# Performance work log

Hardware: AMD Instinct MI355X
Metric: run time of the kernel (lower is better)

The kernel has to match this reference:

```python
"""Two-layer hybrid streaming encoder trunk: one inference step for two request groups sharing weights.

Layer 0 (even): sandwich-normed parallel token mixer = multi-scale retention (RET_H heads, chunk-causal,
chunkwise recurrent with CHUNK=64) + forgetting attention (FOX_H heads, per-frame causal), both fed by one
combined input projection and merged by one output projection; then sandwich-normed memory cross-attention
(X_H heads over MEM_LEN memory tokens); then sandwich-normed squared-ReLU MLP.
Layer 1 (odd): S5 diagonal complex state-space layer (S5_G groups of 16 channels, each with S5_P complex
states, ZOH discretisation, associative scan) + GLU; then memory cross-attention; then squared-ReLU MLP.

Inputs: x_prompt (BATCH,SEQ,D_MODEL); x_sample (DEC_BATCH,DEC_SEQ,D_MODEL);
 cache_ret_state (N_EVEN,DEC_BATCH,RET_H,RET_D,RET_D); cache_fox_k / cache_fox_v (N_EVEN,DEC_BATCH,PAST_LEN,FOX_H,FOX_D);
 cache_fox_logf (N_EVEN,DEC_BATCH,PAST_LEN,FOX_H); state_s5_re / state_s5_im (N_ODD,DEC_BATCH,S5_G,S5_P);
 cache_mem_k / cache_mem_v (DEPTH,DEC_BATCH,MEM_LEN,X_H,X_D); mem_prompt (BATCH,MEM_LEN,D_MODEL); weights.
Returns the tuple:
 y_prompt (BATCH,SEQ,D_MODEL), y_sample (DEC_BATCH,DEC_SEQ,D_MODEL),
 ret_state_prompt (N_EVEN,BATCH,RET_H,RET_D,RET_D), ret_state_sample (N_EVEN,DEC_BATCH,RET_H,RET_D,RET_D),
 fox_k_prompt, fox_v_prompt (N_EVEN,BATCH,SEQ,FOX_H,FOX_D), fox_logf_prompt (N_EVEN,BATCH,SEQ,FOX_H),
 fox_k_sample, fox_v_sample (N_EVEN,DEC_BATCH,DEC_SEQ,FOX_H,FOX_D), fox_logf_sample (N_EVEN,DEC_BATCH,DEC_SEQ,FOX_H),
 s5_re_prompt, s5_im_prompt (N_ODD,BATCH,S5_G,S5_P), s5_re_sample, s5_im_sample (N_ODD,DEC_BATCH,S5_G,S5_P),
 mem_k_prompt, mem_v_prompt (DEPTH,BATCH,MEM_LEN,X_H,X_D).
"""
import numpy as np
import jax
import jax.numpy as jnp
from jax import lax

D_MODEL = 1024
BATCH = 8
SEQ = 8192
DEPTH = 2
DEC_BATCH = 8
DEC_SEQ = 32
PAST_LEN = 4096

CHUNK = 64
Q_BLOCK = 128
N_EVEN = (DEPTH + 1) // 2
N_ODD = DEPTH // 2
RET_H = 4
RET_D = 128
RET_W = RET_H * RET_D
ROPE_BASE = 10000.0
FOX_H = 8
FOX_D = 64
FOX_W = FOX_H * FOX_D
AB_IN = 4 * RET_W + 3 * FOX_W + FOX_H
AB_OUT = RET_W + FOX_W
S5_GROUP = 16
S5_G = D_MODEL // S5_GROUP
S5_P = 64
DT_MIN = 1e-3
DT_MAX = 1e-1
MEM_LEN = 256
X_H = 4
X_D = D_MODEL // X_H
D_FF = 4 * D_MODEL
EPS = 1e-6
NEG_INF = -1e30
F32 = jnp.float32


def _rmsnorm(x, w):
    xf = x.astype(F32)
    y = xf * lax.rsqrt(jnp.mean(xf * xf, axis=-1, keepdims=True) + EPS)
    return y * w.astype(F32)


def _rotary(x, pos):
    half = x.shape[-1] // 2
    inv = ROPE_BASE ** (-jnp.arange(half, dtype=F32) / half)
    ang = pos.astype(F32)[:, None] * inv[None, :]
    cos = jnp.cos(ang)[None, :, None, :]
    sin = jnp.sin(ang)[None, :, None, :]
    xf = x.astype(F32)
    x1, x2 = xf[..., :half], xf[..., half:]
    return jnp.concatenate([x1 * cos - x2 * sin, x2 * cos + x1 * sin], axis=-1)


def _head_groupnorm(o, w):
    mu = jnp.mean(o, axis=-1, keepdims=True)
    var = jnp.mean(jnp.square(o - mu), axis=-1, keepdims=True)
    return (o - mu) * lax.rsqrt(var + EPS) * w.astype(F32)


def _retention(q, k, v, s0, chunk):
    '''Chunk-causal multi-scale retention: weight gamma_h^|t-s| for every s in chunks up to t's chunk.
    q,k,v (B,T,H,d) float32; s0 (B,H,d,d) state before the first frame; returns (B,T,H,d), final state.'''
    B, T, H, d = q.shape
    n = T // chunk
    qc = q.reshape(B, n, chunk, H, d)
    kc = k.reshape(B, n, chunk, H, d)
    vc = v.reshape(B, n, chunk, H, d)
    lg = jnp.log(1.0 - 2.0 ** (-5.0 - jnp.arange(H, dtype=F32)))
    idx = jnp.arange(chunk, dtype=F32)
    dec_in = jnp.exp(lg[:, None, None] * jnp.abs(idx[:, None] - idx[None, :]))
    w_q = jnp.exp(lg[None, :] * (idx[:, None] + 1.0))
    w_k = jnp.exp(lg[None, :] * (chunk - 1.0 - idx[:, None]))
    scores = jnp.einsum('bnihd,bnjhd->bnhij', qc, kc) * dec_in
    intra = jnp.einsum('bnhij,bnjhe->bnihe', scores, vc)
    kv = jnp.einsum('bnjhd,bnjhe->nbhde', kc * w_k[:, :, None], vc)
    decay_chunk = jnp.exp(lg * chunk)[None, :, None, None]

    def step(s, kv_c):
        return s * decay_chunk + kv_c, s

    s_fin, s_before = lax.scan(step, s0, kv)
    inter = jnp.einsum('bnihd,nbhde->bnihe', qc * w_q[:, :, None], s_before)
    return (intra + inter).reshape(B, T, H, d), s_fin


def _fox_attend(q, k, v, cq, ck, qpos, kpos):
    s = jnp.einsum('bqhd,bkhd->bhqk', q, k).astype(F32) * (FOX_D ** -0.5)
    s = s + jnp.swapaxes(cq, 1, 2)[..., :, None] - jnp.swapaxes(ck, 1, 2)[..., None, :]
    s = jnp.where(kpos[None, :] <= qpos[:, None], s, NEG_INF)
    p = jax.nn.softmax(s, axis=-1)
    return jnp.einsum('bhqk,bkhd->bqhd', p.astype(v.dtype), v)


def _fox_prompt(q, k, v, logf):
    B, T, H, Dh = q.shape
    c = jnp.cumsum(logf, axis=1)
    kpos = jnp.arange(T)

    def block(i):
        start = i * Q_BLOCK
        qb = lax.dynamic_slice_in_dim(q, start, Q_BLOCK, axis=1)
        cb = lax.dynamic_slice_in_dim(c, start, Q_BLOCK, axis=1)
        return _fox_attend(qb, k, v, cb, c, start + jnp.arange(Q_BLOCK), kpos)

    out = lax.map(block, jnp.arange(T // Q_BLOCK))
    return jnp.moveaxis(out, 0, 1).reshape(B, T, H, Dh)


def _fox_sample(q, k, v, logf, k_past, v_past, logf_past):
    L = q.shape[1]
    P = k_past.shape[1]
    k_all = jnp.concatenate([k_past.astype(k.dtype), k], axis=1)
    v_all = jnp.concatenate([v_past.astype(v.dtype), v], axis=1)
    c = jnp.cumsum(jnp.concatenate([logf_past.astype(F32), logf], axis=1), axis=1)
    return _fox_attend(q, k_all, v_all, c[:, P:], c, P + jnp.arange(L), jnp.arange(P + L))


def _ab_mixer(h, pos, p, e, st):
    B, T, _ = h.shape
    z = h @ p['w_in_ab'][e]
    splits = [RET_W, 2 * RET_W, 3 * RET_W, 4 * RET_W,
              4 * RET_W + FOX_W, 4 * RET_W + 2 * FOX_W, 4 * RET_W + 3 * FOX_W]
    rq, rk, rv, rg, fq, fk, fv, fl = jnp.split(z, splits, axis=-1)
    rq = _rotary(rq.reshape(B, T, RET_H, RET_D), pos)
    rk = _rotary(rk.reshape(B, T, RET_H, RET_D), pos) * (RET_D ** -0.5)
    rv = rv.reshape(B, T, RET_H, RET_D).astype(F32)
    if st is None:
        s0 = jnp.zeros((B, RET_H, RET_D, RET_D), F32)
        blk = CHUNK
    else:
        s0 = st['ret'][e].astype(F32)
        blk = T
    ro, s_new = _retention(rq, rk, rv, s0, blk)
    ro = _head_groupnorm(ro, p['ret_gn_w'][e]).reshape(B, T, RET_W) * jax.nn.silu(rg.astype(F32))
    fq = fq.reshape(B, T, FOX_H, FOX_D)
    fk = fk.reshape(B, T, FOX_H, FOX_D)
    fv = fv.reshape(B, T, FOX_H, FOX_D)
    logf = jax.nn.log_sigmoid(fl.astype(F32) + p['b_fox_f'][e].astype(F32))
    if st is None:
        fo = _fox_prompt(fq, fk, fv, logf)
    else:
        fo = _fox_sample(fq, fk, fv, logf, st['fox_k'][e], st['fox_v'][e], st['fox_logf'][e])
    mixed = jnp.concatenate([ro.astype(h.dtype), fo.reshape(B, T, FOX_W).astype(h.dtype)], axis=-1)
    return mixed @ p['w_out_ab'][e], (s_new, fk, fv, logf)


def _s5_discretize(lam_re, lam_im, log_dt, b_re, b_im):
    lam_re = lam_re.astype(F32)
    lam_im = lam_im.astype(F32)
    dt = jnp.exp(log_dt.astype(F32))[:, None]
    mag = jnp.exp(lam_re * dt)
    a_re = mag * jnp.cos(lam_im * dt)
    a_im = mag * jnp.sin(lam_im * dt)
    den = lam_re * lam_re + lam_im * lam_im
    num_re = a_re - 1.0
    f_re = (num_re * lam_re + a_im * lam_im) / den
    f_im = (a_im * lam_re - num_re * lam_im) / den
    b_re = b_re.astype(F32)
    b_im = b_im.astype(F32)
    bb_re = f_re[..., None] * b_re - f_im[..., None] * b_im
    bb_im = f_re[..., None] * b_im + f_im[..., None] * b_re
    return a_re, a_im, bb_re, bb_im


def _s5_combine(e1, e2):
    a1r, a1i, b1r, b1i = e1
    a2r, a2i, b2r, b2i = e2
    return (a2r * a1r - a2i * a1i, a2r * a1i + a2i * a1r,
            a2r * b1r - a2i * b1i + b2r, a2r * b1i + a2i * b1r + b2i)


def _s5_mixer(h, p, o, st):
    B, T, _ = h.shape
    u = (h @ p['w_in_c'][o]).astype(F32).reshape(B, T, S5_G, S5_GROUP)
    a_re, a_im, bb_re, bb_im = _s5_discretize(p['s5_lambda_re'][o], p['s5_lambda_im'][o],
                                              p['s5_log_dt'][o], p['s5_b_re'][o], p['s5_b_im'][o])
    bu_re = jnp.einsum('gpc,btgc->btgp', bb_re, u)
    bu_im = jnp.einsum('gpc,btgc->btgp', bb_im, u)
    if st is not None:
        x0_re = st['s5_re'][o].astype(F32)
        x0_im = st['s5_im'][o].astype(F32)
        bu_re = bu_re.at[:, 0].add(a_re * x0_re - a_im * x0_im)
        bu_im = bu_im.at[:, 0].add(a_re * x0_im + a_im * x0_re)
    A_re = jnp.broadcast_to(a_re, bu_re.shape)
    A_im = jnp.broadcast_to(a_im, bu_im.shape)
    _, _, xr, xi = lax.associative_scan(_s5_combine, (A_re, A_im, bu_re, bu_im), axis=1)
    c_re = p['s5_c_re'][o].astype(F32)
    c_im = p['s5_c_im'][o].astype(F32)
    y = (jnp.einsum('gcp,btgp->btgc', c_re, xr) - jnp.einsum('gcp,btgp->btgc', c_im, xi)
         + p['s5_d'][o].astype(F32) * u)
    y = y.reshape(B, T, D_MODEL).astype(h.dtype)
    g = y @ p['w_glu'][o]
    out = g[..., :D_MODEL] * jax.nn.sigmoid(g[..., D_MODEL:])
    return out, (xr[:, -1], xi[:, -1])


def _memory_kv(mem, norm_w, w_k, w_v):
    B, M, _ = mem.shape
    m = _rmsnorm(mem, norm_w).astype(mem.dtype)
    return (m @ w_k).reshape(B, M, X_H, X_D), (m @ w_v).reshape(B, M, X_H, X_D)


def _cross_attn(h, mk, mv, w_q, w_o):
    B, T, _ = h.shape
    q = (h @ w_q).reshape(B, T, X_H, X_D)
    s = jnp.einsum('bthd,bmhd->bhtm', q, mk.astype(q.dtype)).astype(F32) * (X_D ** -0.5)
    pr = jax.nn.softmax(s, axis=-1)
    o = jnp.einsum('bhtm,bmhd->bthd', pr.astype(h.dtype), mv.astype(h.dtype))
    return o.reshape(B, T, D_MODEL) @ w_o


def _sq_relu_mlp(h, w_up, w_down):
    return jnp.square(jax.nn.relu(h @ w_up)) @ w_down


def _run_group(x, pos, p, mem=None, st=None):
    '''mem given: first-chunk group (no history); st given: later-chunk group reading caches.'''
    dt = x.dtype
    new = {'ret': [], 'fox_k': [], 'fox_v': [], 'fox_logf': [], 's5_re': [], 's5_im': [],
           'mem_k': [], 'mem_v': []}
    for layer in range(DEPTH):
        g = p['norm_w'][layer]
        h = _rmsnorm(x, g[0]).astype(dt)
        if layer % 2 == 0:
            mix, (s_ret, fk, fv, flf) = _ab_mixer(h, pos, p, layer // 2, st)
            new['ret'].append(s_ret)
            new['fox_k'].append(fk)
            new['fox_v'].append(fv)
            new['fox_logf'].append(flf)
        else:
            mix, (sr, si) = _s5_mixer(h, p, layer // 2, st)
            new['s5_re'].append(sr)
            new['s5_im'].append(si)
        x = x + _rmsnorm(mix, g[1]).astype(dt)
        h = _rmsnorm(x, g[2]).astype(dt)
        if st is None:
            mk, mv = _memory_kv(mem, p['mem_norm_w'][layer], p['w_xk'][layer], p['w_xv'][layer])
            new['mem_k'].append(mk)
            new['mem_v'].append(mv)
        else:
            mk, mv = st['mem_k'][layer], st['mem_v'][layer]
        x = x + _rmsnorm(_cross_attn(h, mk, mv, p['w_xq'][layer], p['w_xo'][layer]), g[3]).astype(dt)
        h = _rmsnorm(x, g[4]).astype(dt)
        x = x + _rmsnorm(_sq_relu_mlp(h, p['w_up'][layer], p['w_down'][layer]), g[5]).astype(dt)
    return x, new


def setup_inputs(seed: int = 0) -> dict:
    key = jax.random.key(seed)
    ks = jax.random.split(key, 40)

    def nrm(i, shape, scale=1.0):
        return jax.random.normal(ks[i], shape, F32) * scale

    n = jnp.arange(S5_P, dtype=F32)
    return {
        'x_prompt': nrm(0, (BATCH, SEQ, D_MODEL)),
        'x_sample': nrm(1, (DEC_BATCH, DEC_SEQ, D_MODEL)),
        'cache_ret_state': nrm(2, (N_EVEN, DEC_BATCH, RET_H, RET_D, RET_D), 0.5),
        'cache_fox_k': nrm(3, (N_EVEN, DEC_BATCH, PAST_LEN, FOX_H, FOX_D)),
        'cache_fox_v': nrm(4, (N_EVEN, DEC_BATCH, PAST_LEN, FOX_H, FOX_D)),
        'cache_fox_logf': jax.nn.log_sigmoid(2.5 + nrm(5, (N_EVEN, DEC_BATCH, PAST_LEN, FOX_H))),
        'state_s5_re': nrm(6, (N_ODD, DEC_BATCH, S5_G, S5_P), 0.1),
        'state_s5_im': nrm(7, (N_ODD, DEC_BATCH, S5_G, S5_P), 0.1),
        'cache_mem_k': nrm(8, (DEPTH, DEC_BATCH, MEM_LEN, X_H, X_D)),
        'cache_mem_v': nrm(9, (DEPTH, DEC_BATCH, MEM_LEN, X_H, X_D)),
        'mem_prompt': nrm(10, (BATCH, MEM_LEN, D_MODEL)),
        'norm_w': 1.0 + nrm(11, (DEPTH, 6, D_MODEL), 0.05),
        'w_in_ab': nrm(12, (N_EVEN, D_MODEL, AB_IN), D_MODEL ** -0.5),
        'b_fox_f': jax.random.uniform(ks[13], (N_EVEN, FOX_H), F32, 1.0, 4.0),
        'ret_gn_w': 1.0 + nrm(14, (N_EVEN, RET_H, RET_D), 0.05),
        'w_out_ab': nrm(15, (N_EVEN, AB_OUT, D_MODEL), AB_OUT ** -0.5),
        'w_in_c': nrm(16, (N_ODD, D_MODEL, D_MODEL), D_MODEL ** -0.5),
        's5_lambda_re': -0.5 + nrm(17, (N_ODD, S5_G, S5_P), 0.01),
        's5_lambda_im': jnp.pi * n + nrm(18, (N_ODD, S5_G, S5_P), 0.01),
        's5_log_dt': jax.random.uniform(ks[19], (N_ODD, S5_G), F32, float(np.log(DT_MIN)), float(np.log(DT_MAX))),
        's5_b_re': nrm(20, (N_ODD, S5_G, S5_P, S5_GROUP), (2.0 * S5_GROUP) ** -0.5),
        's5_b_im': nrm(21, (N_ODD, S5_G, S5_P, S5_GROUP), (2.0 * S5_GROUP) ** -0.5),
        's5_c_re': nrm(22, (N_ODD, S5_G, S5_GROUP, S5_P), (2.0 * S5_P) ** -0.5),
        's5_c_im': nrm(23, (N_ODD, S5_G, S5_GROUP, S5_P), (2.0 * S5_P) ** -0.5),
        's5_d': nrm(24, (N_ODD, S5_G, S5_GROUP)),
        'w_glu': nrm(25, (N_ODD, D_MODEL, 2 * D_MODEL), D_MODEL ** -0.5),
        'mem_norm_w': 1.0 + nrm(26, (DEPTH, D_MODEL), 0.05),
        'w_xq': nrm(27, (DEPTH, D_MODEL, D_MODEL), D_MODEL ** -0.5),
        'w_xk': nrm(28, (DEPTH, D_MODEL, D_MODEL), D_MODEL ** -0.5),
        'w_xv': nrm(29, (DEPTH, D_MODEL, D_MODEL), D_MODEL ** -0.5),
        'w_xo': nrm(30, (DEPTH, D_MODEL, D_MODEL), D_MODEL ** -0.5),
        'w_up': nrm(31, (DEPTH, D_MODEL, D_FF), D_MODEL ** -0.5),
        'w_down': nrm(32, (DEPTH, D_FF, D_MODEL), D_FF ** -0.5),
    }


def reference(x_prompt, x_sample, cache_ret_state, cache_fox_k, cache_fox_v, cache_fox_logf,
              state_s5_re, state_s5_im, cache_mem_k, cache_mem_v, mem_prompt,
              norm_w, w_in_ab, b_fox_f, ret_gn_w, w_out_ab, w_in_c,
              s5_lambda_re, s5_lambda_im, s5_log_dt, s5_b_re, s5_b_im, s5_c_re, s5_c_im, s5_d, w_glu,
              mem_norm_w, w_xq, w_xk, w_xv, w_xo, w_up, w_down):
    p = {'norm_w': norm_w, 'w_in_ab': w_in_ab, 'b_fox_f': b_fox_f, 'ret_gn_w': ret_gn_w,
         'w_out_ab': w_out_ab, 'w_in_c': w_in_c, 's5_lambda_re': s5_lambda_re,
         's5_lambda_im': s5_lambda_im, 's5_log_dt': s5_log_dt, 's5_b_re': s5_b_re, 's5_b_im': s5_b_im,
         's5_c_re': s5_c_re, 's5_c_im': s5_c_im, 's5_d': s5_d, 'w_glu': w_glu,
         'mem_norm_w': mem_norm_w, 'w_xq': w_xq, 'w_xk': w_xk, 'w_xv': w_xv, 'w_xo': w_xo,
         'w_up': w_up, 'w_down': w_down}
    st = {'ret': cache_ret_state, 'fox_k': cache_fox_k, 'fox_v': cache_fox_v,
          'fox_logf': cache_fox_logf, 's5_re': state_s5_re, 's5_im': state_s5_im,
          'mem_k': cache_mem_k, 'mem_v': cache_mem_v}
    pos_prompt = jnp.arange(x_prompt.shape[1])
    pos_sample = cache_fox_k.shape[2] + jnp.arange(x_sample.shape[1])
    y_prompt, np_ = _run_group(x_prompt, pos_prompt, p, mem=mem_prompt)
    y_sample, ns_ = _run_group(x_sample, pos_sample, p, st=st)
    return (y_prompt, y_sample,
            jnp.stack(np_['ret']), jnp.stack(ns_['ret']),
            jnp.stack(np_['fox_k']), jnp.stack(np_['fox_v']), jnp.stack(np_['fox_logf']),
            jnp.stack(ns_['fox_k']), jnp.stack(ns_['fox_v']), jnp.stack(ns_['fox_logf']),
            jnp.stack(np_['s5_re']), jnp.stack(np_['s5_im']),
            jnp.stack(ns_['s5_re']), jnp.stack(ns_['s5_im']),
            jnp.stack(np_['mem_k']), jnp.stack(np_['mem_v']))
```

## Files before the change

### kernel.hip

```cpp
#include <hip/hip_runtime.h>
#include <hip/hip_cooperative_groups.h>
#include <cstdio>
#include <cstdint>
namespace cg = cooperative_groups;
namespace pg8 {
#define PG8_LAS __attribute__((address_space(3)))
typedef unsigned short bf16_t;
typedef short bf16x8 __attribute__((ext_vector_type(8)));
typedef float f32x4 __attribute__((ext_vector_type(4)));
typedef unsigned u32x4 __attribute__((ext_vector_type(4)));
constexpr int BM = 256, BK = 64, HALF = 128, HTB = HALF * BK * 2  , STAGE_BYTES = 8 * HTB, NXCD = 8, WGM = 8;

__host__ __device__ __forceinline__ int lds_byte(int r, int c) { const int st = (r >> 4) * 2 + (c >> 5), rr = r & 15, cc = c & 31, ob = rr * 64 + cc * 2; return st * 1024 + (ob ^ (((ob >> 9) & 1) << 5)); }
__host__ __device__ __forceinline__ void stage_rc(int b, int& R, int& C) { const int st = b / 1024, sb = b % 1024, swz = sb ^ (((sb >> 9) & 1) << 5); R = (st >> 1) * 16 + swz / 64; C = (st & 1) * 32 + (swz % 64) / 2; }
__host__ __device__ __forceinline__ int perm32(int rho) { const int n = rho >> 4, i = rho & 15; return 8 * (i >> 2) + 4 * n + (i & 3); }

struct Unit { int pm, pn; };
struct Gemm { const bf16_t* A; const bf16_t* Bt; int M, N, K; };

struct StaticOrder {
    int nM, nN, nwg, G, c;
    __host__ __device__ void init(int M, int N, int G_, int c_) { nM = M / BM; nN = N / BM; nwg = nM * nN; G = G_; c = c_; }
    __host__ __device__ bool next(int i, Unit& u) const {
        const long L = (long)i * G + c; if (L >= nwg) return false;
        int wgid = (int)L; { const int q = nwg / NXCD, r = nwg % NXCD, xcd = wgid % NXCD, off = wgid / NXCD; wgid = (xcd < r ? xcd * (q + 1) : r * (q + 1) + (xcd - r) * q) + off; }
        const int nig = WGM * nN, gid = wgid / nig, fm = gid * WGM, gsz = (nM - fm) < WGM ? (nM - fm) : WGM;
        u.pm = fm + ((wgid % nig) % gsz); u.pn = (wgid % nig) / gsz; return true;
    }
    __device__ __forceinline__ void a_ready(const Unit&) const {}
    __device__ __forceinline__ void done(const Unit&) const {}
};

template <class Epi, class Sched, bool ALIGN_EPI = false, bool SP2 = false>
__device__ __forceinline__ void gemm_phase(PG8_LAS unsigned char* lds, const Gemm g, const Sched& S, const Epi& E) {
    int tid_l = threadIdx.x; asm volatile("" : "+v"(tid_l)); const int tid = tid_l, wid = __builtin_amdgcn_readfirstlane(tid >> 6), lane = tid & 63, wr = wid >> 2, wc = wid & 3, fr = lane & 15, fq = lane >> 4;
    const int K = g.K, nt = K / BK;
    unsigned voffA[2], voffB[2];
#pragma unroll
    for (int i = 0; i < 2; ++i) { int R, C; stage_rc(tid * 16 + i * 8192, R, C); const int Rb = Epi::PERM ? ((R & ~31) + perm32(R & 31)) : R;
        voffA[i] = (unsigned)(R * K + C) * 2u; voffB[i] = (unsigned)(Rb * K + C) * 2u; }
    const size_t kstep = (size_t)(BK * 2);
    const size_t hstep = (size_t)HALF * K * 2;
    const size_t tstep = 2 * hstep;
    const unsigned ldsw = (unsigned)wid * 1024u;
    const int aoff = lds_byte(wr * 64 + fr, fq * 8), boff = lds_byte(wc * 32 + fr, fq * 8);
#define PG8_SA(b, h) (((b) * 2 + (h)) * HTB)
#define PG8_SB(b, h) ((4 + (b) * 2 + (h)) * HTB)
#define PG8_STAGE(bufoff, gbase, voff) do { _Pragma("unroll") for (int _i = 0; _i < 2; ++_i) \
        __builtin_amdgcn_global_load_lds((const unsigned*)((const char*)(gbase) + (voff)[_i]), (PG8_LAS unsigned*)(lds + (bufoff) + ldsw + _i * 8192), 16, 0, 0); } while (0)
#define PG8_LDA(dst, b, h) do { _Pragma("unroll") for (int m = 0; m < 4; ++m) _Pragma("unroll") for (int k = 0; k < 2; ++k) dst[m][k] = *(const PG8_LAS bf16x8*)(lds + PG8_SA(b, h) + aoff + m * 2048 + k * 1024); } while (0)
#define PG8_LDB(dst, b, h) do { _Pragma("unroll") for (int n = 0; n < 2; ++n) _Pragma("unroll") for (int k = 0; k < 2; ++k) dst[n][k] = *(const PG8_LAS bf16x8*)(lds + PG8_SB(b, h) + boff + n * 2048 + k * 1024); } while (0)
#define PG8_MMA(ai, bj, At, Bt) do { __builtin_amdgcn_s_setprio(1); _Pragma("unroll") for (int m = 0; m < 4; ++m) _Pragma("unroll") for (int n = 0; n < 2; ++n) _Pragma("unroll") for (int k = 0; k < 2; ++k) \
        acc[ai][bj][m][n] = __builtin_amdgcn_mfma_f32_16x16x32_bf16(Bt[n][k], At[m][k], acc[ai][bj][m][n], 0, 0, 0); __builtin_amdgcn_s_setprio(0); } while (0)
#define PG8_WAIT_V(n) asm volatile("s_waitcnt vmcnt(" #n ")" ::: "memory")
#define PG8_WAIT_L(n) asm volatile("s_waitcnt lgkmcnt(" #n ")" ::: "memory")
#define PG8_BAR __builtin_amdgcn_s_barrier()
#define PG8_SCHED __builtin_amdgcn_sched_barrier(0)
    Unit cur, nxt; int ui = 0;
    if (!S.next(0, cur)) return;
    f32x4 acc[2][2][4][2];
#pragma unroll
    for (int a = 0; a < 2; ++a)
#pragma unroll
        for (int b = 0; b < 2; ++b)
#pragma unroll
            for (int m = 0; m < 4; ++m)
#pragma unroll
                for (int n = 0; n < 2; ++n) acc[a][b][m][n] = (f32x4){0.f, 0.f, 0.f, 0.f};
    bf16x8 At[4][2], B0[2][2], B1[2][2];
    const char* cA = (const char*)g.A + (size_t)cur.pm * tstep; const char* cB = (const char*)g.Bt + (size_t)cur.pn * tstep;
    S.a_ready(cur);
    if constexpr (SP2) {
        PG8_STAGE(PG8_SB(0, 0), cB, voffB); PG8_STAGE(PG8_SB(0, 1), cB + hstep, voffB); PG8_STAGE(PG8_SA(0, 0), cA, voffA); PG8_STAGE(PG8_SA(0, 1), cA + hstep, voffA);
        if (wr == 1) PG8_BAR;
        PG8_WAIT_V(2); PG8_BAR;
        PG8_STAGE(PG8_SB(1, 0), cB + kstep, voffB); PG8_STAGE(PG8_SA(1, 0), cA + kstep, voffA); PG8_STAGE(PG8_SB(1, 1), cB + hstep + kstep, voffB);
        PG8_WAIT_V(6); PG8_BAR;
    } else {
        PG8_STAGE(PG8_SB(0, 0), cB, voffB); PG8_STAGE(PG8_SA(0, 0), cA, voffA); PG8_STAGE(PG8_SB(0, 1), cB + hstep, voffB); PG8_STAGE(PG8_SA(0, 1), cA + hstep, voffA);
        if (wr == 1) PG8_BAR;
        PG8_WAIT_V(4); PG8_BAR;
        PG8_STAGE(PG8_SB(1, 0), cB + kstep, voffB); PG8_STAGE(PG8_SA(1, 0), cA + kstep, voffA); PG8_STAGE(PG8_SB(1, 1), cB + hstep + kstep, voffB);
        PG8_WAIT_V(6); PG8_BAR;
    }
    for (;;) {
        const bool has_next = S.next(ui + 1, nxt);
        const char* nA = has_next ? (const char*)g.A + (size_t)nxt.pm * tstep : cA; const char* nB = has_next ? (const char*)g.Bt + (size_t)nxt.pn * tstep : cB;
        for (int t = 0; t < nt; t += 2) {
            const bool last = (t == nt - 2);
            const char* a1 = cA + (size_t)(t + 1) * kstep;
            const char* a2 = last ? nA : cA + (size_t)(t + 2) * kstep; const char* b2 = last ? nB : cB + (size_t)(t + 2) * kstep;
            const char* a3 = a2 + kstep; const char* b3 = b2 + kstep;
            if (last && has_next) S.a_ready(nxt);
            if constexpr (SP2) {
            PG8_LDB(B0, 0, 0); PG8_LDB(B1, 0, 1); PG8_SCHED; PG8_LDA(At, 0, 0); PG8_STAGE(PG8_SA(1, 1), a1 + hstep, voffA);
            PG8_WAIT_V(8); PG8_WAIT_L(0); PG8_BAR; PG8_MMA(0, 0, At, B0); PG8_MMA(0, 1, At, B1); PG8_BAR; PG8_SCHED;
            PG8_LDA(At, 0, 1); PG8_STAGE(PG8_SB(0, 0), b2, voffB); PG8_STAGE(PG8_SB(0, 1), b2 + hstep, voffB); PG8_STAGE(PG8_SA(0, 0), a2, voffA);
            PG8_WAIT_V(8); PG8_WAIT_L(0); PG8_BAR; PG8_MMA(1, 0, At, B0); PG8_MMA(1, 1, At, B1); PG8_BAR; PG8_SCHED;
            PG8_LDB(B0, 1, 0); PG8_LDB(B1, 1, 1); PG8_SCHED; PG8_LDA(At, 1, 0); PG8_STAGE(PG8_SA(0, 1), a2 + hstep, voffA);
            PG8_WAIT_V(8); PG8_WAIT_L(0); PG8_BAR; PG8_MMA(0, 0, At, B0); PG8_MMA(0, 1, At, B1); PG8_BAR; PG8_SCHED;
            PG8_LDA(At, 1, 1); PG8_STAGE(PG8_SB(1, 0), b3, voffB); PG8_STAGE(PG8_SB(1, 1), b3 + hstep, voffB); PG8_STAGE(PG8_SA(1, 0), a3, voffA);
            PG8_WAIT_V(8); PG8_WAIT_L(0); PG8_BAR; PG8_MMA(1, 0, At, B0); PG8_MMA(1, 1, At, B1); PG8_BAR; PG8_SCHED;
            } else {
            PG8_LDB(B0, 0, 0); PG8_SCHED; PG8_LDA(At, 0, 0); PG8_STAGE(PG8_SA(1, 1), a1 + hstep, voffA);
            PG8_WAIT_L(8); PG8_BAR; PG8_WAIT_L(0); PG8_MMA(0, 0, At, B0); PG8_BAR; PG8_SCHED;
            PG8_LDB(B1, 0, 1); PG8_STAGE(PG8_SB(0, 0), b2, voffB);
            PG8_BAR; PG8_WAIT_L(0); PG8_MMA(0, 1, At, B1); PG8_BAR;
            PG8_LDA(At, 0, 1); PG8_STAGE(PG8_SA(0, 0), a2, voffA);
            PG8_BAR; PG8_WAIT_L(0); PG8_MMA(1, 0, At, B0); PG8_BAR; PG8_SCHED;
            PG8_STAGE(PG8_SB(0, 1), b2 + hstep, voffB);
            PG8_WAIT_V(6); PG8_BAR; PG8_MMA(1, 1, At, B1); PG8_BAR;
            PG8_LDB(B0, 1, 0); PG8_SCHED; PG8_LDA(At, 1, 0); PG8_STAGE(PG8_SA(0, 1), a2 + hstep, voffA);
            PG8_WAIT_L(8); PG8_BAR; PG8_WAIT_L(0); PG8_MMA(0, 0, At, B0); PG8_BAR; PG8_SCHED;
            PG8_LDB(B1, 1, 1); PG8_STAGE(PG8_SB(1, 0), b3, voffB);
            PG8_BAR; PG8_WAIT_L(0); PG8_MMA(0, 1, At, B1); PG8_BAR;
            PG8_LDA(At, 1, 1); PG8_STAGE(PG8_SA(1, 0), a3, voffA);
            PG8_BAR; PG8_WAIT_L(0); PG8_MMA(1, 0, At, B0); PG8_BAR; PG8_SCHED;
            PG8_STAGE(PG8_SB(1, 1), b3 + hstep, voffB);
            PG8_WAIT_V(6); PG8_BAR; PG8_MMA(1, 1, At, B1); PG8_BAR;
            }
        }
        if constexpr (ALIGN_EPI) { if (wr == 0) PG8_BAR; }
        if constexpr (!Epi::AFTER_DRAIN) { E(acc, cur, wr, wc, fr, fq); S.done(cur); }
        if (!has_next) break;
#pragma unroll
        for (int a = 0; a < 2; ++a)
#pragma unroll
            for (int b = 0; b < 2; ++b)
#pragma unroll
                for (int m = 0; m < 4; ++m)
#pragma unroll
                    for (int n = 0; n < 2; ++n) acc[a][b][m][n] = (f32x4){0.f, 0.f, 0.f, 0.f};
        cur = nxt; cA = nA; cB = nB; ++ui;
        if constexpr (ALIGN_EPI) { if (wr == 1) PG8_BAR; }
    }
    PG8_WAIT_V(0);
    if constexpr (!ALIGN_EPI) { if (wr == 0) PG8_BAR; }
    PG8_BAR;
    if constexpr (Epi::AFTER_DRAIN) { E.fused(acc, cur, wr, wc, fr, fq, lds, wid, lane); S.done(cur); }
#undef PG8_SA
#undef PG8_SB
#undef PG8_STAGE
#undef PG8_LDA
#undef PG8_LDB
#undef PG8_MMA
#undef PG8_WAIT_V
#undef PG8_WAIT_L
#undef PG8_BAR
#undef PG8_SCHED
}
}
#ifndef REP_FOX
#define REP_FOX 1
#endif
#ifndef REP_PRO
#define REP_PRO 1
#endif
#ifndef REP_RET
#define REP_RET 1
#endif
#ifndef REP_XA
#define REP_XA 1
#endif
#ifndef REP_S5
#define REP_S5 1
#endif

#define LAS __attribute__((address_space(3)))
typedef unsigned short bf16_t;
typedef short bf16x8 __attribute__((ext_vector_type(8)));
typedef short s16x4 __attribute__((ext_vector_type(4)));
typedef float f32x4 __attribute__((ext_vector_type(4)));
typedef float f32x2 __attribute__((ext_vector_type(2)));
typedef float f32x16 __attribute__((ext_vector_type(16)));
typedef unsigned u32x4 __attribute__((ext_vector_type(4)));
typedef unsigned u32x2 __attribute__((ext_vector_type(2)));
typedef __bf16 bf16x2_t __attribute__((ext_vector_type(2)));
using pg8::Unit;

__device__ __forceinline__ unsigned pk2(float lo, float hi) { f32x2 v = {lo, hi}; bf16x2_t b = __builtin_convertvector(v, bf16x2_t); return __builtin_bit_cast(unsigned, b); }
__device__ __forceinline__ float bflo(unsigned w) { return __uint_as_float(w << 16); }
__device__ __forceinline__ float bfhi(unsigned w) { return __uint_as_float(w & 0xffff0000u); }
__device__ __forceinline__ bf16_t f2bf(float f) { return (bf16_t)(pk2(f, 0.f) & 0xffffu); }
__device__ __forceinline__ float ex2(float x) { return __builtin_amdgcn_exp2f(x); }
__device__ __forceinline__ float wave_sum(float v) {
#pragma unroll
    for (int o = 1; o < 64; o <<= 1) v += __shfl_xor(v, o);
    return v;
}
#define LDSBAR() asm volatile("s_waitcnt lgkmcnt(0)" ::: "memory")
#define MFMA32(a, b, c) __builtin_amdgcn_mfma_f32_32x32x16_bf16((a), (b), (c), 0, 0, 0)
#define MFMA16(a, b, c) __builtin_amdgcn_mfma_f32_16x16x32_bf16((a), (b), (c), 0, 0, 0)

constexpr int DM = 1024, RP = 65536, RS = 256, R = RP + RS, T = 8192, TS = 32, PAST = 4096, TKS = PAST + TS;
constexpr float LOG2E = 1.4426950408889634f;
constexpr float EPS = 1e-6f;
constexpr size_t O_Y = 0, O_RSP = (size_t)R * 1024, O_RSS = O_RSP + 524288, O_FKP = O_RSS + 524288, O_FVP = O_FKP + (size_t)RP * 512,
                 O_LFP = O_FVP + (size_t)RP * 512, O_FKS = O_LFP + (size_t)RP * 8, O_FVS = O_FKS + 131072, O_LFS = O_FVS + 131072,
                 O_S5RP = O_LFS + 2048, O_S5IP = O_S5RP + 32768, O_S5RS = O_S5IP + 32768, O_S5IS = O_S5RS + 32768, O_MK = O_S5IS + 32768,
                 O_MV = O_MK + 4194304, O_END = O_MV + 4194304;
constexpr size_t MiB = 1u << 20;
constexpr size_t WS_W = 1 * MiB, WS_ROPE = 65 * MiB, WS_C2P = 69 * MiB, WS_C2S = 71 * MiB, WS_MEMN = 73 * MiB, WS_MEMK = 81 * MiB, WS_MEMVT = 97 * MiB,
                 WS_S5T = 113 * MiB, WS_LE = 114 * MiB, WS_KVS = 118 * MiB, WS_A = 120 * MiB, WS_B = 249 * MiB, WS_C = 763 * MiB, WS_FKS = 892 * MiB,
                 WS_FVTS = 925 * MiB, WS_END = 960 * MiB;
constexpr size_t W_AB = 0, W_OUT = W_AB + 3840 * 1024, W_INC = W_OUT + 1048576, W_GLU = W_INC + 1048576, W_XQ = W_GLU + 2097152, W_XKV = W_XQ + 2097152,
                 W_XO = W_XKV + 4194304, W_UP = W_XO + 2097152, W_DN = W_UP + 8388608, W_ENDE = W_DN + 8388608;
static_assert(W_ENDE * 2 <= 64 * MiB, "weights region");
constexpr size_t B_RQ = 0, B_RK = (size_t)R * 512, B_RG = 2 * (size_t)R * 512, B_FQ = 3 * (size_t)R * 512, B_FK = 4 * (size_t)R * 512, B_KT = 5 * (size_t)R * 512,
                 B_VT = B_KT + (size_t)RP * 512, B_FVT = B_VT + (size_t)RP * 512, B_KTS = B_FVT + (size_t)RP * 512, B_VTS = B_KTS + 131072, B_ENDE = B_VTS + 131072;
static_assert(B_ENDE * 2 <= 514 * MiB, "region B");
constexpr size_t B_X2 = 129 * MiB / 2;
constexpr int LDS_BYTES = 139264;

struct Params {
    const float* in[33];
    float* out;
    unsigned char* ws;
};

template <int ACT  > struct EpiPlain {
    static constexpr bool PERM = true, AFTER_DRAIN = false;
    bf16_t* O; int ldc; float scale;
    __device__ __forceinline__ void operator()(const f32x4 (&acc)[2][2][4][2], const Unit& u, int wr, int wc, int fr, int fq) const {
        asm volatile("" : "+v"(fr), "+v"(fq));
        bf16_t* base = O + (size_t)(u.pm * 256 + wr * 64 + fr) * ldc + u.pn * 256 + wc * 32 + fq * 8;
#pragma unroll
        for (int ai = 0; ai < 2; ++ai)
#pragma unroll
            for (int m = 0; m < 4; ++m) {
                bf16_t* rp = base + (size_t)(ai * 128 + m * 16) * ldc;
#pragma unroll
                for (int bj = 0; bj < 2; ++bj) {
                    f32x4 v0 = acc[ai][bj][m][0], v1 = acc[ai][bj][m][1];
                    if (ACT == 1) { v0.x = fmaxf(v0.x, 0.f); v0.y = fmaxf(v0.y, 0.f); v0.z = fmaxf(v0.z, 0.f); v0.w = fmaxf(v0.w, 0.f); v0 = v0 * v0;
                                    v1.x = fmaxf(v1.x, 0.f); v1.y = fmaxf(v1.y, 0.f); v1.z = fmaxf(v1.z, 0.f); v1.w = fmaxf(v1.w, 0.f); v1 = v1 * v1; }
                    else { v0 = v0 * scale; v1 = v1 * scale; }
                    u32x4 w; w.x = pk2(v0.x, v0.y); w.y = pk2(v0.z, v0.w); w.z = pk2(v1.x, v1.y); w.w = pk2(v1.z, v1.w);
                    *(u32x4*)(rp + bj * 128) = w;
                }
            }
    }
};
struct EpiGlu {
    static constexpr bool PERM = false, AFTER_DRAIN = false;
    bf16_t* O;
    __device__ __forceinline__ void operator()(const f32x4 (&acc)[2][2][4][2], const Unit& u, int wr, int wc, int fr, int fq) const {
        asm volatile("" : "+v"(fr), "+v"(fq));
#pragma unroll
        for (int ai = 0; ai < 2; ++ai)
#pragma unroll
            for (int m = 0; m < 4; ++m) {
                const int row = u.pm * 256 + ai * 128 + wr * 64 + m * 16 + fr;
                bf16_t* rp = O + (size_t)row * 1024 + u.pn * 128 + wc * 32 + fq * 4;
#pragma unroll
                for (int n = 0; n < 2; ++n) {
                    const f32x4 a = acc[ai][0][m][n], g = acc[ai][1][m][n];
                    f32x4 v;
                    v.x = a.x / (1.f + __expf(-g.x)); v.y = a.y / (1.f + __expf(-g.y)); v.z = a.z / (1.f + __expf(-g.z)); v.w = a.w / (1.f + __expf(-g.w));
                    u32x2 w; w.x = pk2(v.x, v.y); w.y = pk2(v.z, v.w);
                    *(u32x2*)(rp + n * 16) = w;
                }
            }
    }
};
struct EpiMemKV {
    static constexpr bool PERM = false, AFTER_DRAIN = false;
    float* oK; float* oV; bf16_t* mk; bf16_t* mvt; int layer;
    __device__ __forceinline__ void operator()(const f32x4 (&acc)[2][2][4][2], const Unit& u, int wr, int wc, int fr, int fq) const {
        asm volatile("" : "+v"(fr), "+v"(fq));
        const bool isv = u.pn >= 4;
#pragma unroll
        for (int ai = 0; ai < 2; ++ai)
#pragma unroll
            for (int m = 0; m < 4; ++m) {
                const int row = u.pm * 256 + ai * 128 + wr * 64 + m * 16 + fr;
                const int b = row >> 8, mm = row & 255;
#pragma unroll
                for (int bj = 0; bj < 2; ++bj)
#pragma unroll
                    for (int n = 0; n < 2; ++n) {
                        const int col = (u.pn & 3) * 256 + bj * 128 + wc * 32 + n * 16 + fq * 4;
                        const f32x4 v = acc[ai][bj][m][n];
                        if (!isv) {
                            *(f32x4*)(oK + ((size_t)layer * 2048 + row) * 1024 + col) = v;
                            u32x2 w; w.x = pk2(v.x, v.y); w.y = pk2(v.z, v.w);
                            *(u32x2*)(mk + ((size_t)(layer * 16 + b) * 256 + mm) * 1024 + col) = w;
                        } else {
                            *(f32x4*)(oV + ((size_t)layer * 2048 + row) * 1024 + col) = v;
                            bf16_t* p = mvt + ((size_t)(layer * 16 + b) * 1024 + col) * 256 + mm;
                            p[0] = f2bf(v.x); p[256] = f2bf(v.y); p[512] = f2bf(v.z); p[768] = f2bf(v.w);
                        }
                    }
            }
    }
};
__device__ __forceinline__ float logsig(float x) { return x >= 0.f ? -log1pf(__expf(-x)) : x - log1pf(__expf(x)); }
struct EpiAB {
    static constexpr bool PERM = false, AFTER_DRAIN = false;
    bf16_t* B;
    bf16_t* fks; bf16_t* fvts;
    float* out; const float* rope; const float* bfox;
    __device__ __forceinline__ void operator()(const f32x4 (&acc)[2][2][4][2], const Unit& u, int wr, int wc, int fr, int fq) const {
        asm volatile("" : "+v"(fr), "+v"(fq));
        switch (u.pn >> 1) {
            case 0: body<0>(acc, u, wr, wc, fr, fq); break; case 1: body<1>(acc, u, wr, wc, fr, fq); break; case 2: body<2>(acc, u, wr, wc, fr, fq); break;
            case 3: body<3>(acc, u, wr, wc, fr, fq); break; case 4: body<4>(acc, u, wr, wc, fr, fq); break; case 5: body<5>(acc, u, wr, wc, fr, fq); break;
            case 6: body<6>(acc, u, wr, wc, fr, fq); break; default: body<7>(acc, u, wr, wc, fr, fq); break;
        }
    }
    template <int sect> __device__ __forceinline__ void body(const f32x4 (&acc)[2][2][4][2], const Unit& u, int wr, int wc, int fr, int fq) const {
        rowgrp<sect, 0, 0>(acc, u, wr, wc, fr, fq); rowgrp<sect, 0, 1>(acc, u, wr, wc, fr, fq); rowgrp<sect, 0, 2>(acc, u, wr, wc, fr, fq); rowgrp<sect, 0, 3>(acc, u, wr, wc, fr, fq);
        rowgrp<sect, 1, 0>(acc, u, wr, wc, fr, fq); rowgrp<sect, 1, 1>(acc, u, wr, wc, fr, fq); rowgrp<sect, 1, 2>(acc, u, wr, wc, fr, fq); rowgrp<sect, 1, 3>(acc, u, wr, wc, fr, fq);
    }
    template <int sect, int ai, int m> __device__ __forceinline__ void rowgrp(const f32x4 (&acc)[2][2][4][2], const Unit& u, int wr, int wc, int fr, int fq) const {
        const int pn = u.pn;
            {
                const int row = u.pm * 256 + ai * 128 + wr * 64 + m * 16 + fr;
                const bool samp = row >= RP;
                const int rr = row - RP;
                const int b = samp ? (rr >> 5) : (row >> 13);
                const int t = samp ? (rr & 31) : (row & 8191);
                const int pos = samp ? PAST + t : t;
#pragma unroll
                for (int bj = 0; bj < 2; ++bj)
#pragma unroll
                    for (int n = 0; n < 2; ++n) {
                        const int sec = (pn & 1) * 256 + bj * 128 + wc * 32 + n * 16 + fq * 4;
                        f32x4 v = acc[ai][bj][m][n];
                        if constexpr (sect <= 1) {
                            const int hd = sec >> 7, w = sec & 127, i0 = w >> 1;
                            const f32x4 cs = *(const f32x4*)(rope + ((size_t)pos * 64 + i0) * 2);
                            f32x4 o;
                            o.x = v.x * cs.x - v.y * cs.y; o.y = v.y * cs.x + v.x * cs.y;
                            o.z = v.z * cs.z - v.w * cs.w; o.w = v.w * cs.z + v.z * cs.w;
                            if constexpr (sect == 0) {
                                u32x2 wv; wv.x = pk2(o.x, o.y); wv.y = pk2(o.z, o.w);
                                *(u32x2*)(B + B_RQ + (size_t)row * 512 + sec) = wv;
                            } else {
                                o = o * 0.08838834764831845f;
                                u32x2 wv; wv.x = pk2(o.x, o.y); wv.y = pk2(o.z, o.w);
                                *(u32x2*)(B + B_RK + (size_t)row * 512 + sec) = wv;
                                const float lg2 = __log2f(1.f - ex2((float)(-5 - hd)));
                                if (!samp) {
                                    const int j = t & 63; const float wk = ex2(lg2 * (float)(63 - j));
                                    bf16_t* p = B + B_KT + ((size_t)((b * 4 + hd) * 128 + (t >> 6)) * 128 + w) * 64 + j;
                                    p[0] = f2bf(o.x * wk); p[64] = f2bf(o.y * wk); p[128] = f2bf(o.z * wk); p[192] = f2bf(o.w * wk);
                                } else {
                                    const float wk = ex2(lg2 * (float)(31 - t));
                                    bf16_t* p = B + B_KTS + ((size_t)(b * 4 + hd) * 128 + w) * 32 + t;
                                    p[0] = f2bf(o.x * wk); p[32] = f2bf(o.y * wk); p[64] = f2bf(o.z * wk); p[96] = f2bf(o.w * wk);
                                }
                            }
                        } else if constexpr (sect == 2) {
                            const int hd = sec >> 7, w = sec & 127;
                            if (!samp) {
                                bf16_t* p = B + B_VT + ((size_t)((b * 4 + hd) * 128 + (t >> 6)) * 128 + w) * 64 + (t & 63);
                                p[0] = f2bf(v.x); p[64] = f2bf(v.y); p[128] = f2bf(v.z); p[192] = f2bf(v.w);
                            } else {
                                bf16_t* p = B + B_VTS + ((size_t)(b * 4 + hd) * 128 + w) * 32 + t;
                                p[0] = f2bf(v.x); p[32] = f2bf(v.y); p[64] = f2bf(v.z); p[96] = f2bf(v.w);
                            }
                        } else if constexpr (sect == 3) {
                            f32x4 o; o.x = v.x / (1.f + __expf(-v.x)); o.y = v.y / (1.f + __expf(-v.y)); o.z = v.z / (1.f + __expf(-v.z)); o.w = v.w / (1.f + __expf(-v.w));
                            u32x2 wv; wv.x = pk2(o.x, o.y); wv.y = pk2(o.z, o.w);
                            *(u32x2*)(B + B_RG + (size_t)row * 512 + sec) = wv;
                        } else if constexpr (sect == 4) {
                            const f32x4 o = v * (0.125f * LOG2E);
                            u32x2 wv; wv.x = pk2(o.x, o.y); wv.y = pk2(o.z, o.w);
                            *(u32x2*)(B + B_FQ + (size_t)row * 512 + sec) = wv;
                        } else if constexpr (sect == 5) {
                            u32x2 wv; wv.x = pk2(v.x, v.y); wv.y = pk2(v.z, v.w);
                            if (!samp) { *(f32x4*)(out + O_FKP + (size_t)row * 512 + sec) = v; *(u32x2*)(B + B_FK + (size_t)row * 512 + sec) = wv; }
                            else { *(f32x4*)(out + O_FKS + (size_t)rr * 512 + sec) = v; *(u32x2*)(fks + ((size_t)b * TKS + PAST + t) * 512 + sec) = wv; }
                        } else if constexpr (sect == 6) {
                            if (!samp) {
                                *(f32x4*)(out + O_FVP + (size_t)row * 512 + sec) = v;
                                bf16_t* p = B + B_FVT + ((size_t)b * 512 + sec) * T + t;
                                p[0] = f2bf(v.x); p[T] = f2bf(v.y); p[2 * T] = f2bf(v.z); p[3 * T] = f2bf(v.w);
                            } else {
                                *(f32x4*)(out + O_FVS + (size_t)rr * 512 + sec) = v;
                                bf16_t* p = fvts + ((size_t)b * 512 + sec) * TKS + PAST + t;
                                p[0] = f2bf(v.x); p[TKS] = f2bf(v.y); p[2 * TKS] = f2bf(v.z); p[3 * TKS] = f2bf(v.w);
                            }
                        } else {
                            if (sec < 8) {
                                const f32x4 bb = *(const f32x4*)(bfox + sec);
                                f32x4 o; o.x = logsig(v.x + bb.x); o.y = logsig(v.y + bb.y); o.z = logsig(v.z + bb.z); o.w = logsig(v.w + bb.w);
                                if (!samp) *(f32x4*)(out + O_LFP + (size_t)row * 8 + sec) = o;
                                else *(f32x4*)(out + O_LFS + (size_t)rr * 8 + sec) = o;
                            }
                        }
                    }
                asm volatile("" ::: "memory");
            }
    }
};

__device__ __forceinline__ void wtrans(const float* __restrict__ src, int K, int Ns, bf16_t* dst, int Nd, int mode, int gtid, int gsz) {
    const int items = Nd * (K >> 3);
    for (int it = gtid; it < items; it += gsz) {
        const int n = it % Nd, k0 = (it / Nd) << 3;
        int col = n; bool z = false;
        if (mode == 1) { if (n < 1024) { const int w = n & 127; col = (n & ~127) + (w >> 1) + 64 * (w & 1); } else if (n >= 3592) z = true; }
        else if (mode == 2) { col = ((n >> 7) & 1) * 1024 + (n >> 8) * 128 + (n & 127); }
        const float* s = src + (size_t)k0 * Ns + (z ? 0 : col);
        float v0 = s[0], v1 = s[(size_t)Ns], v2 = s[2 * (size_t)Ns], v3 = s[3 * (size_t)Ns], v4 = s[4 * (size_t)Ns], v5 = s[5 * (size_t)Ns], v6 = s[6 * (size_t)Ns], v7 = s[7 * (size_t)Ns];
        u32x4 o; o.x = pk2(v0, v1); o.y = pk2(v2, v3); o.z = pk2(v4, v5); o.w = pk2(v6, v7);
        if (z) o = (u32x4){0u, 0u, 0u, 0u};
        *(u32x4*)(dst + (size_t)n * K + k0) = o;
    }
}
__device__ __forceinline__ void ttrans(const float* __restrict__ src, int rows, int C, bf16_t* dst, size_t dpitch, int gtid, int gsz) {
    const int items = C * (rows >> 3);
    for (int it = gtid; it < items; it += gsz) {
        const int c = it % C, r0 = (it / C) << 3;
        const float* s = src + (size_t)r0 * C + c;
        float v0 = s[0], v1 = s[(size_t)C], v2 = s[2 * (size_t)C], v3 = s[3 * (size_t)C], v4 = s[4 * (size_t)C], v5 = s[5 * (size_t)C], v6 = s[6 * (size_t)C], v7 = s[7 * (size_t)C];
        u32x4 o; o.x = pk2(v0, v1); o.y = pk2(v2, v3); o.z = pk2(v4, v5); o.w = pk2(v6, v7);
        *(u32x4*)(dst + (size_t)c * dpitch + r0) = o;
    }
}
__device__ __forceinline__ void cvt8(const float* __restrict__ s, bf16_t* d) {
    const f32x4 a = *(const f32x4*)s, b = *(const f32x4*)(s + 4);
    u32x4 o; o.x = pk2(a.x, a.y); o.y = pk2(a.z, a.w); o.z = pk2(b.x, b.y); o.w = pk2(b.z, b.w);
    *(u32x4*)d = o;
}
__device__ __forceinline__ void norm_row(const float* xr, const float* g, bf16_t* orow, int lane) {
    f32x4 v[4]; float s = 0.f;
#pragma unroll
    for (int j = 0; j < 4; ++j) { v[j] = ((const f32x4*)xr)[lane + 64 * j]; s += (v[j].x * v[j].x + v[j].y * v[j].y) + (v[j].z * v[j].z + v[j].w * v[j].w); }
    const float rstd = rsqrtf(wave_sum(s) * (1.f / 1024.f) + EPS);
#pragma unroll
    for (int j = 0; j < 4; ++j) { const f32x4 gg = ((const f32x4*)g)[lane + 64 * j]; const f32x4 o = v[j] * rstd * gg; u32x2 w; w.x = pk2(o.x, o.y); w.y = pk2(o.z, o.w); ((u32x2*)orow)[lane + 64 * j] = w; }
}
struct RnRow { f32x4 x[4]; u32x2 m[4]; };
__device__ __forceinline__ void rn_load(RnRow& r, const bf16_t* mix, const float* xp, const float* xs, int row, int lane) {
    const float* xr = row < RP ? xp + (size_t)row * 1024 : xs + (size_t)(row - RP) * 1024;
#pragma unroll
    for (int j = 0; j < 4; ++j) { r.x[j] = __builtin_nontemporal_load((const f32x4*)xr + lane + 64 * j); r.m[j] = __builtin_nontemporal_load((const u32x2*)(mix + (size_t)row * 1024) + lane + 64 * j); }
}
__device__ __forceinline__ void rn_proc(const RnRow& r, const float* ga, const float* gb, float* xout, bf16_t* h, int row, int lane) {
    f32x4 xv[4], mv[4]; float s = 0.f;
#pragma unroll
    for (int j = 0; j < 4; ++j) {
        const u32x2 w = r.m[j];
        mv[j] = (f32x4){bflo(w.x), bfhi(w.x), bflo(w.y), bfhi(w.y)};
        s += (mv[j].x * mv[j].x + mv[j].y * mv[j].y) + (mv[j].z * mv[j].z + mv[j].w * mv[j].w);
    }
    const float rm = rsqrtf(wave_sum(s) * (1.f / 1024.f) + EPS);
    float s2 = 0.f;
#pragma unroll
    for (int j = 0; j < 4; ++j) {
        const f32x4 gg = ((const f32x4*)ga)[lane + 64 * j];
        xv[j] = r.x[j] + mv[j] * rm * gg;
        ((f32x4*)(xout + (size_t)row * 1024))[lane + 64 * j] = xv[j];
        s2 += (xv[j].x * xv[j].x + xv[j].y * xv[j].y) + (xv[j].z * xv[j].z + xv[j].w * xv[j].w);
    }
    if (gb) {
        const float rx = rsqrtf(wave_sum(s2) * (1.f / 1024.f) + EPS);
#pragma unroll
        for (int j = 0; j < 4; ++j) { const f32x4 gg = ((const f32x4*)gb)[lane + 64 * j]; const f32x4 o = xv[j] * rx * gg; u32x2 w; w.x = pk2(o.x, o.y); w.y = pk2(o.z, o.w); ((u32x2*)(h + (size_t)row * 1024))[lane + 64 * j] = w; }
    }
}
__device__ __forceinline__ void resnorm_phase(const bf16_t* mix, const float* xp, const float* xs, const float* ga, const float* gb, float* xout, bf16_t* h, int gw, int ngw, int lane) {
    int row = gw * 2;
    if (row >= R) return;
    RnRow a0, a1, b0, b1;
    rn_load(a0, mix, xp, xs, row, lane); rn_load(a1, mix, xp, xs, row + 1, lane);
    for (;;) {
        const int nrow = row + ngw * 2;
        const bool more = nrow < R;
        if (more) { rn_load(b0, mix, xp, xs, nrow, lane); rn_load(b1, mix, xp, xs, nrow + 1, lane); }
        rn_proc(a0, ga, gb, xout, h, row, lane); rn_proc(a1, ga, gb, xout, h, row + 1, lane);
        if (!more) break;
        a0 = b0; a1 = b1; row = nrow;
    }
}

__device__ __forceinline__ float ret_lg2(int h) { return __log2f(1.f - ex2((float)(-5 - h))); }
__device__ __forceinline__ void ret_passA(const Params& P, int wid, int lane) {
    bf16_t* B = (bf16_t*)(P.ws + WS_B);
    bf16_t* KV = (bf16_t*)(P.ws + WS_C);
    bf16_t* KVS = (bf16_t*)(P.ws + WS_KVS);
    const int l32 = lane & 31, hh = lane >> 5;
    const int mt = wid >> 1, nt0 = (wid & 1) * 2;
    for (int u = blockIdx.x; u < 4096 + 32; u += gridDim.x) {
        const bool samp = u >= 4096;
        f32x16 d0 = {}, d1 = {};
        if (!samp) {
            const bf16_t* vt = B + B_VT + (size_t)u * 8192; const bf16_t* kt = B + B_KT + (size_t)u * 8192;
#pragma unroll
            for (int ks = 0; ks < 4; ++ks) {
                const bf16x8 a = *(const bf16x8*)(vt + (32 * mt + l32) * 64 + 16 * ks + 8 * hh);
                const bf16x8 b0 = *(const bf16x8*)(kt + (32 * nt0 + l32) * 64 + 16 * ks + 8 * hh);
                const bf16x8 b1 = *(const bf16x8*)(kt + (32 * nt0 + 32 + l32) * 64 + 16 * ks + 8 * hh);
                d0 = MFMA32(a, b0, d0); d1 = MFMA32(a, b1, d1);
            }
            bf16_t* o = KV + (size_t)u * 16384;
#pragma unroll
            for (int r = 0; r < 16; ++r) { const int e = 32 * mt + (r & 3) + 8 * (r >> 2) + 4 * hh; o[e * 128 + 32 * nt0 + l32] = f2bf(d0[r]); o[e * 128 + 32 * nt0 + 32 + l32] = f2bf(d1[r]); }
        } else {
            const int bh = u - 4096, hd = bh & 3;
            const bf16_t* vt = B + B_VTS + (size_t)bh * 4096; const bf16_t* kt = B + B_KTS + (size_t)bh * 4096;
#pragma unroll
            for (int ks = 0; ks < 2; ++ks) {
                const bf16x8 a = *(const bf16x8*)(vt + (32 * mt + l32) * 32 + 16 * ks + 8 * hh);
                const bf16x8 b0 = *(const bf16x8*)(kt + (32 * nt0 + l32) * 32 + 16 * ks + 8 * hh);
                const bf16x8 b1 = *(const bf16x8*)(kt + (32 * nt0 + 32 + l32) * 32 + 16 * ks + 8 * hh);
                d0 = MFMA32(a, b0, d0); d1 = MFMA32(a, b1, d1);
            }
            const float g32 = ex2(ret_lg2(hd) * 32.f);
            const float* s0 = P.in[2] + (size_t)bh * 16384; float* so = P.out + O_RSS + (size_t)bh * 16384; bf16_t* sb = KVS + (size_t)bh * 16384;
#pragma unroll
            for (int r = 0; r < 16; ++r) {
                const int e = 32 * mt + (r & 3) + 8 * (r >> 2) + 4 * hh;
#pragma unroll
                for (int q = 0; q < 2; ++q) {
                    const int dp = 32 * nt0 + 32 * q + l32, d = (dp >> 1) + 64 * (dp & 1);
                    const float s = s0[d * 128 + e];
                    so[d * 128 + e] = s * g32 + (q ? d1[r] : d0[r]);
                    sb[e * 128 + dp] = f2bf(s);
                }
            }
        }
    }
}
__device__ __forceinline__ void ret_passB(const Params& P, int tid) {
    unsigned* KV = (unsigned*)(P.ws + WS_C);
    for (int i = blockIdx.x * 512 + tid; i < 32 * 8192; i += gridDim.x * 512) {
        const int bh = i >> 13, idx = i & 8191;
        const float dec = ex2(ret_lg2(bh & 3) * 64.f);
        unsigned* p = KV + (size_t)bh * 128 * 8192 + idx;
        float s0 = 0.f, s1 = 0.f;
        for (int n0 = 0; n0 < 128; n0 += 16) {
            unsigned v[16];
#pragma unroll
            for (int k = 0; k < 16; ++k) v[k] = p[(size_t)(n0 + k) * 8192];
#pragma unroll
            for (int k = 0; k < 16; ++k) { p[(size_t)(n0 + k) * 8192] = pk2(s0, s1); s0 = s0 * dec + bflo(v[k]); s1 = s1 * dec + bfhi(v[k]); }
        }
        const int e = idx >> 6, dp = (idx & 63) * 2;
        float* so = P.out + O_RSP + (size_t)bh * 16384;
        so[(dp >> 1) * 128 + e] = s0;
        so[((dp >> 1) + 64) * 128 + e] = s1;
    }
}
template <int L> __device__ __forceinline__ void ret_unitC(const Params& P, LAS float* red, int bh, int n, int wid, int lane) {
    const bf16_t* B = (const bf16_t*)(P.ws + WS_B);
    const int l32 = lane & 31, hh = lane >> 5, hd = bh & 3, b = bh >> 2;
    const int et = wid >> 1, it = wid & 1;
    const bool act = (L == 64) || (it == 0);
    const int row0 = (L == 64) ? (b * T + n * 64) : (RP + b * 32);
    const bf16_t* sbef = (L == 64) ? (const bf16_t*)(P.ws + WS_C) + (size_t)(bh * 128 + n) * 16384 : (const bf16_t*)(P.ws + WS_KVS) + (size_t)bh * 16384;
    const bf16_t* vt = (L == 64) ? B + B_VT + (size_t)(bh * 128 + n) * 8192 : B + B_VTS + (size_t)bh * 4096;
    const float lg2 = ret_lg2(hd);
    const int i = 32 * it + l32;
    f32x16 acc = {};
    float s1 = 0.f, s2 = 0.f;
    if (act) {
        bf16x8 qf[8];
#pragma unroll
        for (int ks = 0; ks < 8; ++ks) qf[ks] = *(const bf16x8*)(B + B_RQ + (size_t)(row0 + i) * 512 + hd * 128 + 16 * ks + 8 * hh);
#pragma unroll
        for (int ks = 0; ks < 8; ++ks) { const bf16x8 a = *(const bf16x8*)(sbef + (32 * et + l32) * 128 + 16 * ks + 8 * hh); acc = MFMA32(a, qf[ks], acc); }
        acc = acc * ex2(lg2 * (float)(i + 1));
#pragma unroll
        for (int jt = 0; jt < L / 32; ++jt) {
            f32x16 sc = {};
#pragma unroll
            for (int ks = 0; ks < 8; ++ks) { const bf16x8 a = *(const bf16x8*)(B + B_RK + (size_t)(row0 + 32 * jt + l32) * 512 + hd * 128 + 16 * ks + 8 * hh); sc = MFMA32(a, qf[ks], sc); }
#pragma unroll
            for (int r = 0; r < 16; ++r) { const int j = 32 * jt + (r & 3) + 8 * (r >> 2) + 4 * hh; const int dd = i > j ? i - j : j - i; sc[r] = sc[r] * ex2(lg2 * (float)dd); }
#pragma unroll
            for (int s = 0; s < 2; ++s) {
                u32x4 pw; pw.x = pk2(sc[8 * s], sc[8 * s + 1]); pw.y = pk2(sc[8 * s + 2], sc[8 * s + 3]); pw.z = pk2(sc[8 * s + 4], sc[8 * s + 5]); pw.w = pk2(sc[8 * s + 6], sc[8 * s + 7]);
                const bf16x8 pf = __builtin_bit_cast(bf16x8, pw);
                const bf16_t* vb = vt + (32 * et + l32) * L + 32 * jt + 16 * s + 4 * hh;
                const u32x2 lo = *(const u32x2*)vb, hi = *(const u32x2*)(vb + 8);
                const u32x4 vw = {lo.x, lo.y, hi.x, hi.y};
                acc = MFMA32(__builtin_bit_cast(bf16x8, vw), pf, acc);
            }
        }
#pragma unroll
        for (int r = 0; r < 16; ++r) { s1 += acc[r]; s2 += acc[r] * acc[r]; }
        s1 += __shfl_xor(s1, 32); s2 += __shfl_xor(s2, 32);
        if (hh == 0) { red[et * 64 + i] = s1; red[256 + et * 64 + i] = s2; }
    }
    __syncthreads();
    if (act) {
        const float t1 = red[i] + red[64 + i] + red[128 + i] + red[192 + i];
        const float t2 = red[256 + i] + red[320 + i] + red[384 + i] + red[448 + i];
        const float mu = t1 * (1.f / 128.f), var = fmaxf(t2 * (1.f / 128.f) - mu * mu, 0.f), rstd = rsqrtf(var + EPS);
        const float* gw = P.in[14] + hd * 128;
        bf16_t* mixed = (bf16_t*)(P.ws + WS_A);
#pragma unroll
        for (int g = 0; g < 4; ++g) {
            const int e = 32 * et + 8 * g + 4 * hh;
            const f32x4 w4 = *(const f32x4*)(gw + e);
            const u32x2 gt = *(const u32x2*)(B + B_RG + (size_t)(row0 + i) * 512 + hd * 128 + e);
            f32x4 o;
            o.x = (acc[4 * g] - mu) * rstd * w4.x * bflo(gt.x); o.y = (acc[4 * g + 1] - mu) * rstd * w4.y * bfhi(gt.x);
            o.z = (acc[4 * g + 2] - mu) * rstd * w4.z * bflo(gt.y); o.w = (acc[4 * g + 3] - mu) * rstd * w4.w * bfhi(gt.y);
            u32x2 w; w.x = pk2(o.x, o.y); w.y = pk2(o.z, o.w);
            *(u32x2*)(mixed + (size_t)(row0 + i) * 1024 + hd * 128 + e) = w;
        }
    }
    __syncthreads();
}

struct FoxUnit { const bf16_t* Q; const bf16_t* K; const bf16_t* VT; const float* c2; bf16_t* O; int vtp, qpos0, nq, ntiles, Tk; };
constexpr int FOX_BUF = 18432, FOX_VOFF = 9216, FOX_COFF = 17920;
__device__ __forceinline__ void fox_unit(LAS unsigned char* lds, const FoxUnit U, int tid, int wid, int lane) {
    const int l32 = lane & 31, hh = lane >> 5;
    const bool active = wid * 32 < U.nq;
    bf16x8 qf[4];
#pragma unroll
    for (int s = 0; s < 4; ++s) qf[s] = active ? *(const bf16x8*)(U.Q + (size_t)(wid * 32 + l32) * 512 + 16 * s + 8 * hh) : (bf16x8){0, 0, 0, 0, 0, 0, 0, 0};
    const int wq_lo = U.qpos0 + wid * 32, wq_hi = wq_lo + 31, qpos = wq_lo + l32;
    float m = -INFINITY, l = 0.f; f32x16 o0 = {}, o1 = {};
    const int srow = tid >> 3, sch = tid & 7;
    u32x4 kr, vr; float cr = 0.f;
#define FOX_LOAD(t) do { int key_ = (t) * 64 + srow; key_ = key_ < U.Tk ? key_ : U.Tk - 1; kr = *(const u32x4*)(U.K + (size_t)key_ * 512 + sch * 8); \
        vr = *(const u32x4*)(U.VT + (size_t)srow * U.vtp + (t) * 64 + sch * 8); \
        if (tid < 64) { int kc_ = (t) * 64 + tid; kc_ = kc_ < U.Tk ? kc_ : U.Tk - 1; cr = U.c2[kc_]; } } while (0)
#define FOX_STORE(bi) do { LAS unsigned char* kb_ = lds + (bi) * FOX_BUF; *(LAS u32x4*)(kb_ + srow * 144 + sch * 16) = kr; \
        *(LAS u32x2*)(kb_ + FOX_VOFF + srow * 136 + sch * 16) = (u32x2){vr.x, vr.y}; *(LAS u32x2*)(kb_ + FOX_VOFF + srow * 136 + sch * 16 + 8) = (u32x2){vr.z, vr.w}; \
        if (tid < 64) *(LAS float*)(kb_ + FOX_COFF + tid * 4) = -cr; } while (0)
    FOX_LOAD(0); FOX_STORE(0);
    __syncthreads();
    for (int t = 0; t < U.ntiles; ++t) {
        const bool more = t + 1 < U.ntiles;
        if (more) FOX_LOAD(t + 1);
        if (active && t * 64 <= wq_hi) {
            LAS unsigned char* kb = lds + (t & 1) * FOX_BUF;
            f32x16 p0, p1;
#pragma unroll
            for (int g = 0; g < 4; ++g) {
                const f32x4 c0 = *(LAS f32x4*)(kb + FOX_COFF + (8 * g + 4 * hh) * 4), c1 = *(LAS f32x4*)(kb + FOX_COFF + (32 + 8 * g + 4 * hh) * 4);
                p0[4 * g] = c0.x; p0[4 * g + 1] = c0.y; p0[4 * g + 2] = c0.z; p0[4 * g + 3] = c0.w;
                p1[4 * g] = c1.x; p1[4 * g + 1] = c1.y; p1[4 * g + 2] = c1.z; p1[4 * g + 3] = c1.w;
            }
#pragma unroll
            for (int s = 0; s < 4; ++s) {
                const bf16x8 a0 = *(LAS bf16x8*)(kb + l32 * 144 + (2 * s + hh) * 16), a1 = *(LAS bf16x8*)(kb + (32 + l32) * 144 + (2 * s + hh) * 16);
                p0 = MFMA32(a0, qf[s], p0); p1 = MFMA32(a1, qf[s], p1);
            }
            if (t * 64 + 63 > wq_lo) {
#pragma unroll
                for (int r = 0; r < 16; ++r) { const int key = t * 64 + (r & 3) + 8 * (r >> 2) + 4 * hh; if (key > qpos) p0[r] = -INFINITY; if (key + 32 > qpos) p1[r] = -INFINITY; }
            }
            float mx = fmaxf(p0[0], p1[0]);
#pragma unroll
            for (int r = 1; r < 16; ++r) mx = fmaxf(mx, fmaxf(p0[r], p1[r]));
            mx = fmaxf(mx, __shfl_xor(mx, 32));
            const float mn = fmaxf(m, mx), alpha = ex2(m - mn); m = mn;
            float rs = 0.f;
#pragma unroll
            for (int r = 0; r < 16; ++r) { p0[r] = ex2(p0[r] - mn); p1[r] = ex2(p1[r] - mn); rs += p0[r] + p1[r]; }
            l = l * alpha + rs; o0 = o0 * alpha; o1 = o1 * alpha;
#pragma unroll
            for (int s = 0; s < 4; ++s) {
                u32x4 pw;
                if (s < 2) { pw.x = pk2(p0[8 * s], p0[8 * s + 1]); pw.y = pk2(p0[8 * s + 2], p0[8 * s + 3]); pw.z = pk2(p0[8 * s + 4], p0[8 * s + 5]); pw.w = pk2(p0[8 * s + 6], p0[8 * s + 7]); }
                else { const int q = 8 * (s - 2); pw.x = pk2(p1[q], p1[q + 1]); pw.y = pk2(p1[q + 2], p1[q + 3]); pw.z = pk2(p1[q + 4], p1[q + 5]); pw.w = pk2(p1[q + 6], p1[q + 7]); }
                const bf16x8 pf = __builtin_bit_cast(bf16x8, pw);
                LAS unsigned char* vb = kb + FOX_VOFF + l32 * 136 + (16 * s + 4 * hh) * 2;
                const u32x2 a = *(LAS u32x2*)vb, b = *(LAS u32x2*)(vb + 16), c = *(LAS u32x2*)(vb + 32 * 136), d = *(LAS u32x2*)(vb + 32 * 136 + 16);
                const u32x4 v0 = {a.x, a.y, b.x, b.y}, v1 = {c.x, c.y, d.x, d.y};
                o0 = MFMA32(__builtin_bit_cast(bf16x8, v0), pf, o0); o1 = MFMA32(__builtin_bit_cast(bf16x8, v1), pf, o1);
            }
        }
        if (more) FOX_STORE((t + 1) & 1);
        __syncthreads();
    }
#undef FOX_LOAD
#undef FOX_STORE
    if (active) {
        const float inv = 1.f / (l + __shfl_xor(l, 32));
        bf16_t* op = U.O + (size_t)(wid * 32 + l32) * 1024 + 4 * hh;
#pragma unroll
        for (int g = 0; g < 4; ++g) {
            u32x2 w; w.x = pk2(o0[4 * g] * inv, o0[4 * g + 1] * inv); w.y = pk2(o0[4 * g + 2] * inv, o0[4 * g + 3] * inv); *(u32x2*)(op + 8 * g) = w;
            w.x = pk2(o1[4 * g] * inv, o1[4 * g + 1] * inv); w.y = pk2(o1[4 * g + 2] * inv, o1[4 * g + 3] * inv); *(u32x2*)(op + 32 + 8 * g) = w;
        }
    }
}
__device__ __forceinline__ void fox_phase(const Params& P, LAS unsigned char* lds, int tid, int wid, int lane) {
    const bf16_t* B = (const bf16_t*)(P.ws + WS_B);
    bf16_t* mixed = (bf16_t*)(P.ws + WS_A);
    for (int it = blockIdx.x; it < 1024 + 64; it += gridDim.x) {
        if (it < 1024) {
            const int bh = it >> 4, pi = it & 15, b = bh >> 3, hd = bh & 7;
#pragma unroll 1
            for (int k = 0; k < 2; ++k) {
                const int qb = k ? 31 - pi : pi;
                FoxUnit U;
                U.Q = B + B_FQ + (size_t)(b * T + qb * 256) * 512 + hd * 64; U.K = B + B_FK + (size_t)b * T * 512 + hd * 64;
                U.VT = B + B_FVT + (size_t)(b * 512 + hd * 64) * T; U.c2 = (const float*)(P.ws + WS_C2P) + (size_t)bh * T;
                U.O = mixed + (size_t)(b * T + qb * 256) * 1024 + 512 + hd * 64; U.vtp = T; U.qpos0 = qb * 256; U.nq = 256; U.ntiles = 4 * (qb + 1); U.Tk = T;
                fox_unit(lds, U, tid, wid, lane);
            }
        } else {
            const int bh = it - 1024, b = bh >> 3, hd = bh & 7;
            FoxUnit U;
            U.Q = B + B_FQ + (size_t)(RP + b * 32) * 512 + hd * 64; U.K = (const bf16_t*)(P.ws + WS_FKS) + (size_t)b * TKS * 512 + hd * 64;
            U.VT = (const bf16_t*)(P.ws + WS_FVTS) + (size_t)(b * 512 + hd * 64) * TKS; U.c2 = (const float*)(P.ws + WS_C2S) + (size_t)bh * TKS;
            U.O = mixed + (size_t)(RP + b * 32) * 1024 + 512 + hd * 64; U.vtp = TKS; U.qpos0 = PAST; U.nq = 32; U.ntiles = 65; U.Tk = TKS;
            fox_unit(lds, U, tid, wid, lane);
        }
    }
}

constexpr int XA_BUF = 16896;
__device__ __forceinline__ void xattn_unit(LAS unsigned char* lds, const bf16_t* Q, const bf16_t* Kb, const bf16_t* VTb, bf16_t* O, int nwaves, int tid, int wid, int lane) {
    const int l32 = lane & 31, hh = lane >> 5;
    const bool active = wid < nwaves;
    bf16x8 qf[16];
#pragma unroll
    for (int s = 0; s < 16; ++s) qf[s] = active ? *(const bf16x8*)(Q + (size_t)(wid * 32 + l32) * 1024 + 16 * s + 8 * hh) : (bf16x8){0, 0, 0, 0, 0, 0, 0, 0};
    f32x16 S[4];
    bf16x8 pf[16];
    float m1 = 0.f, l1 = 0.f, a1 = 0.f, a2 = 0.f;
    u32x4 r0, r1;
    const int i0 = tid, i1 = tid + 512;
    const bf16_t* g0 = Kb + (size_t)(i0 >> 5) * 1024 + (i0 & 31) * 8; const bf16_t* g1 = Kb + (size_t)(i1 >> 5) * 1024 + (i1 & 31) * 8;
    const bf16_t* h0 = VTb + (size_t)(i0 >> 5) * 256 + (i0 & 31) * 8; const bf16_t* h1 = VTb + (size_t)(i1 >> 5) * 256 + (i1 & 31) * 8;
#define XA_LOAD(tt) do { if ((tt) < 8) { r0 = *(const u32x4*)g0; r1 = *(const u32x4*)g1; g0 += 32 * 1024; g1 += 32 * 1024; asm volatile("" : "+v"(g0), "+v"(g1)); } \
        else { r0 = *(const u32x4*)h0; r1 = *(const u32x4*)h1; h0 += 32 * 256; h1 += 32 * 256; asm volatile("" : "+v"(h0), "+v"(h1)); } } while (0)
#define XA_STORE(bi) do { LAS unsigned char* b_ = lds + (bi) * XA_BUF; *(LAS u32x4*)(b_ + (i0 >> 5) * 528 + (i0 & 31) * 16) = r0; *(LAS u32x4*)(b_ + (i1 >> 5) * 528 + (i1 & 31) * 16) = r1; } while (0)
#define XA_HALF(hf, mm, ll) do { float mx_ = S[0][0]; \
        _Pragma("unroll") for (int k = 0; k < 4; ++k) _Pragma("unroll") for (int r = 0; r < 16; ++r) mx_ = fmaxf(mx_, S[k][r]); \
        mx_ = fmaxf(mx_, __shfl_xor(mx_, 32)); float l_ = 0.f; \
        _Pragma("unroll") for (int k = 0; k < 4; ++k) { \
            _Pragma("unroll") for (int r = 0; r < 16; ++r) { S[k][r] = ex2(S[k][r] - mx_); l_ += S[k][r]; } \
            _Pragma("unroll") for (int s = 0; s < 2; ++s) { u32x4 pw; pw.x = pk2(S[k][8 * s], S[k][8 * s + 1]); pw.y = pk2(S[k][8 * s + 2], S[k][8 * s + 3]); pw.z = pk2(S[k][8 * s + 4], S[k][8 * s + 5]); pw.w = pk2(S[k][8 * s + 6], S[k][8 * s + 7]); \
                pf[8 * (hf) + 2 * k + s] = __builtin_bit_cast(bf16x8, pw); } } \
        mm = mx_; ll = l_ + __shfl_xor(l_, 32); } while (0)
    XA_LOAD(0); XA_STORE(0);
    __syncthreads();
#pragma unroll
    for (int tt = 0; tt < 16; ++tt) {
        if (tt + 1 < 16) XA_LOAD(tt + 1);
        LAS unsigned char* buf = lds + (tt & 1) * XA_BUF;
        if (active) {
            if (tt < 8) {
                f32x16 s = {};
#pragma unroll
                for (int k = 0; k < 16; ++k) { const bf16x8 a = *(LAS bf16x8*)(buf + l32 * 528 + (2 * k + hh) * 16); s = MFMA32(a, qf[k], s); }
                S[tt & 3] = s;
                if (tt == 3) XA_HALF(0, m1, l1);
                if (tt == 7) {
                    float m2, l2; XA_HALF(1, m2, l2);
                    const float mm = fmaxf(m1, m2); a1 = ex2(m1 - mm); a2 = ex2(m2 - mm);
                    const float inv = 1.f / (a1 * l1 + a2 * l2); a1 *= inv; a2 *= inv;
                }
            } else {
                f32x16 o1 = {}, o2 = {};
#pragma unroll
                for (int k = 0; k < 16; ++k) {
                    LAS unsigned char* vb = buf + l32 * 528 + (16 * k + 4 * hh) * 2;
                    const u32x2 a = *(LAS u32x2*)vb, b = *(LAS u32x2*)(vb + 16);
                    const u32x4 vw = {a.x, a.y, b.x, b.y};
                    if (k < 8) o1 = MFMA32(__builtin_bit_cast(bf16x8, vw), pf[k], o1); else o2 = MFMA32(__builtin_bit_cast(bf16x8, vw), pf[k], o2);
                }
                bf16_t* op = O + (size_t)(wid * 32 + l32) * 1024 + 32 * (tt - 8) + 4 * hh;
#pragma unroll
                for (int g = 0; g < 4; ++g) { u32x2 w; w.x = pk2(o1[4 * g] * a1 + o2[4 * g] * a2, o1[4 * g + 1] * a1 + o2[4 * g + 1] * a2); w.y = pk2(o1[4 * g + 2] * a1 + o2[4 * g + 2] * a2, o1[4 * g + 3] * a1 + o2[4 * g + 3] * a2); *(u32x2*)(op + 8 * g) = w; }
            }
        }
        if (tt + 1 < 16) XA_STORE((tt + 1) & 1);
        __syncthreads();
    }
#undef XA_HALF
#undef XA_LOAD
#undef XA_STORE
}
__device__ __forceinline__ void xattn_phase(const Params& P, LAS unsigned char* lds, int layer, int tid, int wid, int lane) {
    const bf16_t* XQ = (const bf16_t*)(P.ws + WS_B);
    bf16_t* XO = (bf16_t*)(P.ws + WS_B) + B_X2;
    const bf16_t* MK = (const bf16_t*)(P.ws + WS_MEMK); const bf16_t* MVT = (const bf16_t*)(P.ws + WS_MEMVT);
    for (int it = blockIdx.x; it < 1024 + 32; it += gridDim.x) {
        int row0, set, hd, nw;
        if (it < 1024) { const int pm = it >> 2; hd = it & 3; row0 = pm * 256; set = layer * 16 + (pm >> 5); nw = 8; }
        else { const int q = it - 1024, b = q >> 2; hd = q & 3; row0 = RP + b * 32; set = layer * 16 + 8 + b; nw = 1; }
        xattn_unit(lds, XQ + (size_t)row0 * 1024 + hd * 256, MK + (size_t)set * 262144 + hd * 256, MVT + ((size_t)set * 1024 + hd * 256) * 256, XO + (size_t)row0 * 1024 + hd * 256, nw, tid, wid, lane);
    }
}

__device__ __forceinline__ void s5_run(LAS unsigned char* wl, const bf16_t* U, bf16_t* Y, int row0, int L, int g, f32x2 a, float& xr, float& xi, bool outp,
                                       const bf16_t* SB5, const bf16_t* SC5, const float* s5d, int lane) {
    const int l32 = lane & 31, hh = lane >> 5, l16 = lane & 15, q4 = lane >> 4;
    bf16x8 bfr[4], cfr[4];
#pragma unroll
    for (int k = 0; k < 4; ++k) { bfr[k] = *(const bf16x8*)(SB5 + ((size_t)(g * 4 + k) * 64 + lane) * 8); cfr[k] = *(const bf16x8*)(SC5 + ((size_t)(g * 4 + k) * 64 + lane) * 8); }
    const f32x4 dv = *(const f32x4*)(s5d + g * 16 + 4 * q4);
    for (int sc = 0; sc < L / 32; ++sc) {
        const int r0 = row0 + sc * 32;
        const bf16x8 uf = *(const bf16x8*)(U + (size_t)(r0 + l32) * 1024 + g * 16 + 8 * hh);
        const f32x16 z = {};
        const f32x16 d0 = MFMA32(uf, bfr[0], z), d1 = MFMA32(uf, bfr[1], z), d2 = MFMA32(uf, bfr[2], z), d3 = MFMA32(uf, bfr[3], z);
#pragma unroll
        for (int r = 0; r < 16; ++r) {
            const int tok = (r & 3) + 8 * (r >> 2) + 4 * hh;
            *(LAS f32x2*)(wl + tok * 528 + l32 * 8) = (f32x2){d0[r], d2[r]};
            *(LAS f32x2*)(wl + tok * 528 + (32 + l32) * 8) = (f32x2){d1[r], d3[r]};
        }
        LDSBAR();
#pragma unroll 8
        for (int t = 0; t < 32; ++t) {
            const f32x2 bu = *(LAS f32x2*)(wl + t * 528 + lane * 8);
            const float nr = a.x * xr - a.y * xi + bu.x, ni = a.x * xi + a.y * xr + bu.y;
            xr = nr; xi = ni;
            if (outp) { asm volatile("" ::: "memory"); *(LAS float*)(wl + t * 528 + lane * 4) = __uint_as_float(pk2(xr, xi)); }
        }
        LDSBAR();
        if (outp) {
#pragma unroll
            for (int tb = 0; tb < 2; ++tb) {
                f32x4 acc = {0.f, 0.f, 0.f, 0.f};
#pragma unroll
                for (int ks = 0; ks < 4; ++ks) { const bf16x8 xf = *(LAS bf16x8*)(wl + (16 * tb + l16) * 528 + (32 * ks + 8 * q4) * 2); acc = MFMA16(cfr[ks], xf, acc); }
                const size_t off = (size_t)(r0 + 16 * tb + l16) * 1024 + g * 16 + 4 * q4;
                const u32x2 uu = *(const u32x2*)(U + off);
                f32x4 y; y.x = acc.x + dv.x * bflo(uu.x); y.y = acc.y + dv.y * bfhi(uu.x); y.z = acc.z + dv.z * bflo(uu.y); y.w = acc.w + dv.w * bfhi(uu.y);
                u32x2 w; w.x = pk2(y.x, y.y); w.y = pk2(y.z, y.w);
                *(u32x2*)(Y + off) = w;
            }
        }
        LDSBAR();
    }
}
constexpr int S5_NSEG = 16, S5_LSEG = 512;
__device__ __forceinline__ void s5_phase(const Params& P, LAS unsigned char* lds, int pass, int wid, int lane) {
    const bf16_t* U = (const bf16_t*)(P.ws + WS_B);
    bf16_t* Y = (bf16_t*)(P.ws + WS_B) + B_X2;
    const f32x2* S5A = (const f32x2*)(P.ws + WS_S5T); const f32x2* S5AL = S5A + 4096;
    const bf16_t* SB5 = (const bf16_t*)(P.ws + WS_S5T + 65536); const bf16_t* SC5 = SB5 + 131072;
    f32x2* LE = (f32x2*)(P.ws + WS_LE);
    LAS unsigned char* wl = lds + wid * 16896;
    const int nunits = (pass == 1) ? 8 * (S5_NSEG - 1) * 8 : 8 * S5_NSEG * 8 + 64;
    for (int it = blockIdx.x; it < nunits; it += gridDim.x) {
        if (pass == 1) {
            const int g8 = it & 7, seg = (it >> 3) % (S5_NSEG - 1), b = (it >> 3) / (S5_NSEG - 1), g = g8 * 8 + wid;
            float xr = 0.f, xi = 0.f;
            s5_run(wl, U, Y, b * T + seg * S5_LSEG, S5_LSEG, g, S5A[g * 64 + lane], xr, xi, false, SB5, SC5, P.in[24], lane);
            LE[((size_t)(b * S5_NSEG + seg) * 64 + g) * 64 + lane] = (f32x2){xr, xi};
        } else if (it < 8 * S5_NSEG * 8) {
            const int g8 = it & 7, seg = (it >> 3) & (S5_NSEG - 1), b = it >> 7, g = g8 * 8 + wid;
            const f32x2 aL = S5AL[g * 64 + lane];
            float xr = 0.f, xi = 0.f;
            for (int s = 0; s < seg; ++s) { const f32x2 le = LE[((size_t)(b * S5_NSEG + s) * 64 + g) * 64 + lane]; const float nr = aL.x * xr - aL.y * xi + le.x, ni = aL.x * xi + aL.y * xr + le.y; xr = nr; xi = ni; }
            s5_run(wl, U, Y, b * T + seg * S5_LSEG, S5_LSEG, g, S5A[g * 64 + lane], xr, xi, true, SB5, SC5, P.in[24], lane);
            if (seg == S5_NSEG - 1) { P.out[O_S5RP + (size_t)(b * 64 + g) * 64 + lane] = xr; P.out[O_S5IP + (size_t)(b * 64 + g) * 64 + lane] = xi; }
        } else {
            const int q = it - 8 * S5_NSEG * 8, g8 = q & 7, b = q >> 3, g = g8 * 8 + wid;
            float xr = P.in[6][(size_t)(b * 64 + g) * 64 + lane], xi = P.in[7][(size_t)(b * 64 + g) * 64 + lane];
            s5_run(wl, U, Y, RP + b * 32, 32, g, S5A[g * 64 + lane], xr, xi, true, SB5, SC5, P.in[24], lane);
            P.out[O_S5RS + (size_t)(b * 64 + g) * 64 + lane] = xr; P.out[O_S5IS + (size_t)(b * 64 + g) * 64 + lane] = xi;
        }
    }
}

__device__ __forceinline__ void prologue(const Params& P, int tid, int wid, int lane) {
    const int gtid = blockIdx.x * 512 + tid, gsz = gridDim.x * 512;
    const int gw = blockIdx.x * 8 + wid, ngw = gridDim.x * 8;
    bf16_t* W = (bf16_t*)(P.ws + WS_W);
    wtrans(P.in[12], 1024, 3592, W + W_AB, 3840, 1, gtid, gsz);
    wtrans(P.in[15], 1024, 1024, W + W_OUT, 1024, 0, gtid, gsz);
    wtrans(P.in[16], 1024, 1024, W + W_INC, 1024, 0, gtid, gsz);
    wtrans(P.in[25], 1024, 2048, W + W_GLU, 2048, 2, gtid, gsz);
    for (int l = 0; l < 2; ++l) {
        wtrans(P.in[27] + (size_t)l * 1048576, 1024, 1024, W + W_XQ + (size_t)l * 1048576, 1024, 0, gtid, gsz);
        wtrans(P.in[28] + (size_t)l * 1048576, 1024, 1024, W + W_XKV + (size_t)l * 2097152, 1024, 0, gtid, gsz);
        wtrans(P.in[29] + (size_t)l * 1048576, 1024, 1024, W + W_XKV + (size_t)l * 2097152 + 1048576, 1024, 0, gtid, gsz);
        wtrans(P.in[30] + (size_t)l * 1048576, 1024, 1024, W + W_XO + (size_t)l * 1048576, 1024, 0, gtid, gsz);
        wtrans(P.in[31] + (size_t)l * 4194304, 1024, 4096, W + W_UP + (size_t)l * 4194304, 4096, 0, gtid, gsz);
        wtrans(P.in[32] + (size_t)l * 4194304, 4096, 1024, W + W_DN + (size_t)l * 4194304, 1024, 0, gtid, gsz);
    }
    {
        float* rope = (float*)(P.ws + WS_ROPE);
        for (int i = gtid; i < 8192 * 64; i += gsz) {
            const int pos = i >> 6, k = i & 63;
            const double inv = exp2(-(double)k * (13.287712379549449 / 64.0));
            const double ang = (double)pos * inv;
            rope[2 * i] = (float)cos(ang); rope[2 * i + 1] = (float)sin(ang);
        }
    }
    {
        f32x2* S5A = (f32x2*)(P.ws + WS_S5T); f32x2* S5AL = S5A + 4096;
        bf16_t* SB5 = (bf16_t*)(P.ws + WS_S5T + 65536); bf16_t* SC5 = SB5 + 131072;
        for (int i = gtid; i < 4096; i += gsz) {
            const int g = i >> 6, p = i & 63;
            const double lr = P.in[17][i], li = P.in[18][i], dt = exp((double)P.in[19][g]);
            const double mag = exp(lr * dt), ar = mag * cos(li * dt), ai = mag * sin(li * dt);
            S5A[i] = (f32x2){(float)ar, (float)ai};
            const double magL = exp(lr * dt * S5_LSEG);
            S5AL[i] = (f32x2){(float)(magL * cos(li * dt * S5_LSEG)), (float)(magL * sin(li * dt * S5_LSEG))};
            const double den = lr * lr + li * li, nre = ar - 1.0;
            const double fr = (nre * lr + ai * li) / den, fi = (ai * lr - nre * li) / den;
            const float* br = P.in[20] + (size_t)i * 16; const float* bi = P.in[21] + (size_t)i * 16;
#pragma unroll
            for (int part = 0; part < 2; ++part)
#pragma unroll
                for (int h2 = 0; h2 < 2; ++h2) {
                    float v[8];
#pragma unroll
                    for (int k = 0; k < 8; ++k) { const int c = 8 * h2 + k; v[k] = part == 0 ? (float)(fr * br[c] - fi * bi[c]) : (float)(fr * bi[c] + fi * br[c]); }
                    u32x4 o; o.x = pk2(v[0], v[1]); o.y = pk2(v[2], v[3]); o.z = pk2(v[4], v[5]); o.w = pk2(v[6], v[7]);
                    const int kb = 2 * part + (p >> 5), ln = (p & 31) + 32 * h2;
                    *(u32x4*)(SB5 + ((size_t)(g * 4 + kb) * 64 + ln) * 8) = o;
                }
        }
        for (int i = gtid; i < 64 * 4 * 64; i += gsz) {
            const int ln = i & 63, ks = (i >> 6) & 3, g = i >> 8;
            const int c = ln & 15;
            float v[8];
#pragma unroll
            for (int k = 0; k < 8; ++k) { const int kidx = 32 * ks + 8 * (ln >> 4) + k, p = kidx >> 1; v[k] = (kidx & 1) ? -P.in[23][((size_t)g * 16 + c) * 64 + p] : P.in[22][((size_t)g * 16 + c) * 64 + p]; }
            u32x4 o; o.x = pk2(v[0], v[1]); o.y = pk2(v[2], v[3]); o.z = pk2(v[4], v[5]); o.w = pk2(v[6], v[7]);
            *(u32x4*)(SC5 + (size_t)i * 8) = o;
        }
    }
    {
        bf16_t* FKS = (bf16_t*)(P.ws + WS_FKS); bf16_t* FVTS = (bf16_t*)(P.ws + WS_FVTS);
        for (int i = gtid; i < 8 * PAST * 64; i += gsz) { const int b = i / (PAST * 64), r = i % (PAST * 64); cvt8(P.in[3] + (size_t)i * 8, FKS + (size_t)b * TKS * 512 + (size_t)r * 8); }
        for (int b = 0; b < 8; ++b) ttrans(P.in[4] + (size_t)b * PAST * 512, PAST, 512, FVTS + (size_t)b * 512 * TKS, TKS, gtid, gsz);
        bf16_t* MK = (bf16_t*)(P.ws + WS_MEMK); bf16_t* MVT = (bf16_t*)(P.ws + WS_MEMVT);
        for (int i = gtid; i < 2 * 8 * 32768; i += gsz) { const int lb = i >> 15, r = i & 32767, l = lb >> 3, b = lb & 7; cvt8(P.in[8] + (size_t)i * 8, MK + (size_t)(l * 16 + 8 + b) * 262144 + (size_t)r * 8); }
        for (int lb = 0; lb < 16; ++lb) { const int l = lb >> 3, b = lb & 7; ttrans(P.in[9] + (size_t)lb * 262144, 256, 1024, MVT + (size_t)(l * 16 + 8 + b) * 262144, 256, gtid, gsz); }
    }
    {
        bf16_t* H = (bf16_t*)(P.ws + WS_A); bf16_t* MEMN = (bf16_t*)(P.ws + WS_MEMN);
        for (int row = gw; row < R + 4096; row += ngw) {
            if (row < R) { const float* xr = row < RP ? P.in[0] + (size_t)row * 1024 : P.in[1] + (size_t)(row - RP) * 1024; norm_row(xr, P.in[11], H + (size_t)row * 1024, lane); }
            else { const int q = row - R, l = q >> 11, r = q & 2047; norm_row(P.in[10] + (size_t)r * 1024, P.in[26] + l * 1024, MEMN + (size_t)q * 1024, lane); }
        }
    }
}
__device__ __forceinline__ void cumsum_task(const Params& P, int q, int lane) {
    const bool samp = q >= 64; const int bh = q & 63, b = bh >> 3, hd = bh & 7;
    const int n = samp ? TKS : T;
    float* dst = samp ? (float*)(P.ws + WS_C2S) + (size_t)bh * TKS : (float*)(P.ws + WS_C2P) + (size_t)bh * T;
    float carry = 0.f;
    for (int base0 = 0; base0 < n; base0 += 512) {
        float vv[8];
#pragma unroll
        for (int k = 0; k < 8; ++k) {
            const int idx = base0 + 64 * k + lane; float v = 0.f;
            if (idx < n) {
                if (!samp) v = P.out[O_LFP + ((size_t)b * T + idx) * 8 + hd];
                else v = idx < PAST ? P.in[5][((size_t)b * PAST + idx) * 8 + hd] : P.out[O_LFS + ((size_t)b * 32 + idx - PAST) * 8 + hd];
            }
            vv[k] = v;
        }
#pragma unroll
        for (int k = 0; k < 8; ++k) {
            const int idx = base0 + 64 * k + lane; float v = vv[k];
#pragma unroll
            for (int o = 1; o < 64; o <<= 1) { const float t = __shfl_up(v, o); if (lane >= o) v += t; }
            if (idx < n) dst[idx] = (carry + v) * LOG2E;
            carry += __shfl(v, 63);
        }
    }
}

template <class Epi> __device__ __forceinline__ void run_gemm(LAS unsigned char* lds, const bf16_t* A, const bf16_t* Bt, int M, int N, int K, const Epi& E) {
    pg8::Gemm g{A, Bt, M, N, K}; pg8::StaticOrder S; S.init(M, N, (int)gridDim.x, (int)blockIdx.x);
#ifndef GEMM_REP
#define GEMM_REP 1
#endif
#pragma unroll 1
    for (int rep_ = 0; rep_ < GEMM_REP; ++rep_)
    pg8::gemm_phase<Epi, pg8::StaticOrder, true, true>(lds, g, S, E);
}

#define XB_TMO      128
#define XB_XCNT(j)  (256  + 64 * (j))
#define XB_XSUB(j)  (1280 + 64 * (j))
#define XB_XGEN(j)  (2304 + 64 * (j))
#define XB_TOP      3328
#define XB_TOPGEN   3392
#define XCD_BAR_WORDS 3456
#define XB_SPIN_CAP (1u << 18)

__device__ __forceinline__ unsigned xb_ld(unsigned* p)              { return __hip_atomic_load(p, __ATOMIC_RELAXED, __HIP_MEMORY_SCOPE_AGENT); }
__device__ __forceinline__ unsigned xb_add(unsigned* p, unsigned v) { return __hip_atomic_fetch_add(p, v, __ATOMIC_RELAXED, __HIP_MEMORY_SCOPE_AGENT); }
__device__ __forceinline__ unsigned xb_xcc_id() { return (unsigned)__builtin_amdgcn_s_getreg((3 << 11) | 20) & 0xFu; }
#define XB_SPIN(cond, bar) do { unsigned _sp = 0; while (cond) { __builtin_amdgcn_s_sleep(1); \
    if ((++_sp & 255u) == 0u) { if (xb_ld(&(bar)[XB_TMO])) break; if (_sp > XB_SPIN_CAP) { atomicAdd(&(bar)[XB_TMO], 1u); break; } } } } while (0)

struct XcdBarrier {
    unsigned* bar; unsigned x;
    volatile LAS unsigned* st;
};

__device__ __forceinline__ XcdBarrier xcd_barrier_post(unsigned* bar, volatile LAS unsigned* st) {
    XcdBarrier b; b.bar = bar; b.x = xb_xcc_id(); b.st = st;
    if (threadIdx.x == 0) (void)xb_add(&bar[XB_XCNT(b.x)], 1u);
    return b;
}
__device__ __forceinline__ void xcd_barrier_complete(unsigned* bar, unsigned x, unsigned& nloc, unsigned& nx) {
    const unsigned G = gridDim.x * gridDim.y * gridDim.z;
    unsigned sum, cnt, mine, sp = 0u;
    for (;;) {
        sum = 0u; cnt = 0u; mine = 0u;
#pragma unroll
        for (unsigned j = 0; j < 16; ++j) { const unsigned c = xb_ld(&bar[XB_XCNT(j)]); sum += c; cnt += (c > 0u) ? 1u : 0u; mine = (j == x) ? c : mine; }
        if (sum == G) break;
        __builtin_amdgcn_s_sleep(1);
        if ((++sp & 255u) == 0u) { if (xb_ld(&bar[XB_TMO])) break; if (sp > XB_SPIN_CAP) { atomicAdd(&bar[XB_TMO], 1u); break; } }
    }
    nloc = mine > 0u ? mine : 1u; nx = cnt > 0u ? cnt : 1u;
}

__device__ __forceinline__ void xcd_barrier(const XcdBarrier& b) {
    asm volatile("s_waitcnt vmcnt(0)" ::: "memory");
    __syncthreads();
    if (threadIdx.x == 0) {
        unsigned* bar = b.bar;
        __builtin_amdgcn_s_waitcnt(0);
        unsigned nloc = b.st[0], nx = b.st[1];
        if (nloc == 0u) { xcd_barrier_complete(bar, b.x, nloc, nx); b.st[0] = nloc; b.st[1] = nx; }
        const unsigned old = xb_add(&bar[XB_XSUB(b.x)], 1u);
        const unsigned gen = old / nloc;
        if (old + 1u == (gen + 1u) * nloc) {
            __builtin_amdgcn_fence(__ATOMIC_RELEASE, "agent");
            asm volatile("s_waitcnt vmcnt(0)" ::: "memory");
            const unsigned og = xb_add(&bar[XB_TOP], 1u);
            const unsigned tg = og / nx;
            if (og + 1u == (tg + 1u) * nx) xb_add(&bar[XB_TOPGEN], 1u);
            else XB_SPIN(xb_ld(&bar[XB_TOPGEN]) == tg, bar);
            __builtin_amdgcn_fence(__ATOMIC_ACQUIRE, "agent");
            xb_add(&bar[XB_XGEN(b.x)], 1u);
            asm volatile("s_waitcnt vmcnt(0)" ::: "memory");
        } else {
            XB_SPIN(xb_ld(&bar[XB_XGEN(b.x)]) == gen, bar);
            __builtin_amdgcn_fence(__ATOMIC_ACQUIRE, "agent");
            asm volatile("s_waitcnt vmcnt(0)" ::: "memory");
        }
    }
    __syncthreads();
}

__device__ __forceinline__ void gbar(unsigned* ctr, int& gen) {
    asm volatile("s_waitcnt vmcnt(0) lgkmcnt(0)" ::: "memory");
    __syncthreads();
    if (threadIdx.x == 0) {
        __builtin_amdgcn_fence(__ATOMIC_RELEASE, "agent");
        asm volatile("s_waitcnt vmcnt(0)" ::: "memory");
        const unsigned target = (unsigned)(gen + 1) * gridDim.x;
        __hip_atomic_fetch_add(ctr, 1u, __ATOMIC_RELAXED, __HIP_MEMORY_SCOPE_AGENT);
        while (__hip_atomic_load(ctr, __ATOMIC_RELAXED, __HIP_MEMORY_SCOPE_AGENT) < target) __builtin_amdgcn_s_sleep(2);
        __builtin_amdgcn_fence(__ATOMIC_ACQUIRE, "agent");
        asm volatile("s_waitcnt vmcnt(0)" ::: "memory");
    }
    __syncthreads();
    ++gen;
}
#define PHASE_BEGIN if (ph >= ph_lo && ph < ph_hi) { int tid = threadIdx.x; asm volatile("" : "+v"(tid)); const int lane = tid & 63, wid = __builtin_amdgcn_readfirstlane(tid >> 6); const int gw = blockIdx.x * 8 + wid, ngw = gridDim.x * 8; (void)lane; (void)gw; (void)ngw;
#define PHASE_END   if (ph + 1 < ph_hi) { if (ph == 0) { grid.sync(); if (threadIdx.x == 0) (void)xb_add(&xbar.bar[XB_XCNT(xbar.x)], 1u); } else xcd_barrier(xbar); } } ++ph;
template <int layer> __device__ __forceinline__ void layer_phases(const Params& P, LAS unsigned char* lds, cg::grid_group& grid, int& ph, const XcdBarrier& xbar, int ph_lo, int ph_hi, bf16_t* W, bf16_t* A, bf16_t* B, bf16_t* C, float* xo, float* xo_s) {
        const float* nw = P.in[11] + layer * 6144;
        if constexpr (layer == 1) {
            PHASE_BEGIN { EpiPlain<0> E{B, 1024, 1.f}; run_gemm(lds, A, W + W_INC, R, 1024, 1024, E); } PHASE_END
            PHASE_BEGIN for (int rp_ = 0; rp_ < REP_S5; ++rp_) s5_phase(P, lds, 1, wid, lane); PHASE_END
            PHASE_BEGIN for (int rp_ = 0; rp_ < REP_S5; ++rp_) s5_phase(P, lds, 2, wid, lane); PHASE_END
            PHASE_BEGIN { EpiGlu E{C}; run_gemm(lds, B + B_X2, W + W_GLU, R, 2048, 1024, E); } PHASE_END
            PHASE_BEGIN resnorm_phase(C, xo, xo_s, nw + 1024, nw + 2048, xo, A, gw, ngw, lane); PHASE_END
        }
        PHASE_BEGIN { EpiPlain<0> E{B, 1024, 0.0625f * LOG2E}; run_gemm(lds, A, W + W_XQ + (size_t)layer * 1048576, R, 1024, 1024, E); } PHASE_END
        PHASE_BEGIN for (int rp_ = 0; rp_ < REP_XA; ++rp_) xattn_phase(P, lds, layer, tid, wid, lane); PHASE_END
        PHASE_BEGIN { EpiPlain<0> E{C, 1024, 1.f}; run_gemm(lds, B + B_X2, W + W_XO + (size_t)layer * 1048576, R, 1024, 1024, E); } PHASE_END
        PHASE_BEGIN resnorm_phase(C, xo, xo_s, nw + 3072, nw + 4096, xo, A, gw, ngw, lane); PHASE_END
        PHASE_BEGIN { EpiPlain<1> E{B, 4096, 1.f}; run_gemm(lds, A, W + W_UP + (size_t)layer * 4194304, R, 4096, 1024, E); } PHASE_END
        PHASE_BEGIN { EpiPlain<0> E{C, 1024, 1.f}; run_gemm(lds, B, W + W_DN + (size_t)layer * 4194304, R, 1024, 4096, E); } PHASE_END
        PHASE_BEGIN resnorm_phase(C, xo, xo_s, nw + 5120, layer == 0 ? nw + 6144 : nullptr, xo, A, gw, ngw, lane); PHASE_END
    }
__global__ void __launch_bounds__(512) mega_fwd(Params P, int ph_lo, int ph_hi) {
    extern __shared__ __attribute__((aligned(16))) unsigned char lds_raw[];
    LAS unsigned char* lds = (LAS unsigned char*)lds_raw;
    cg::grid_group grid = cg::this_grid();
    bf16_t* W = (bf16_t*)(P.ws + WS_W);
    bf16_t* A = (bf16_t*)(P.ws + WS_A);
    bf16_t* B = (bf16_t*)(P.ws + WS_B);
    bf16_t* C = (bf16_t*)(P.ws + WS_C);
    float* xo = P.out; float* xo_s = P.out + (size_t)RP * 1024;
    int ph = 0;
    unsigned* barw = (unsigned*)(P.ws + 4096);
    if (blockIdx.x == 0) for (int i = threadIdx.x; i < XCD_BAR_WORDS; i += 512) __hip_atomic_store(barw + i, 0u, __ATOMIC_RELAXED, __HIP_MEMORY_SCOPE_AGENT);
    volatile LAS unsigned* bst = (volatile LAS unsigned*)(lds + LDS_BYTES - 64);
    if (threadIdx.x == 0) { bst[0] = 0u; bst[1] = 0u; }
    __syncthreads();
    XcdBarrier xbar; xbar.bar = barw; xbar.x = xb_xcc_id(); xbar.st = bst;

    PHASE_BEGIN for (int rp_ = 0; rp_ < REP_PRO; ++rp_) prologue(P, tid, wid, lane); PHASE_END
    PHASE_BEGIN {
        EpiAB E{B, (bf16_t*)(P.ws + WS_FKS), (bf16_t*)(P.ws + WS_FVTS), P.out, (const float*)(P.ws + WS_ROPE), P.in[13]};
        run_gemm(lds, A, W + W_AB, R, 3840, 1024, E);
        for (int l = 0; l < 2; ++l) {
            EpiMemKV E2{P.out + O_MK, P.out + O_MV, (bf16_t*)(P.ws + WS_MEMK), (bf16_t*)(P.ws + WS_MEMVT), l};
            run_gemm(lds, (const bf16_t*)(P.ws + WS_MEMN) + (size_t)l * 2048 * 1024, W + W_XKV + (size_t)l * 2097152, 2048, 2048, 1024, E2);
        }
    } PHASE_END
    PHASE_BEGIN { for (int rp_ = 0; rp_ < REP_RET; ++rp_) { ret_passA(P, wid, lane); if (blockIdx.x < 16) cumsum_task(P, blockIdx.x * 8 + wid, lane); } } PHASE_END
    PHASE_BEGIN ret_passB(P, tid); PHASE_END
    PHASE_BEGIN {
        LAS float* red = (LAS float*)lds;
        for (int rp_ = 0; rp_ < REP_RET; ++rp_)
        for (int u = blockIdx.x; u < 4096 + 32; u += gridDim.x) { if (u < 4096) ret_unitC<64>(P, red, u >> 7, u & 127, wid, lane); else ret_unitC<32>(P, red, u - 4096, 0, wid, lane); }
        __syncthreads();
        for (int rp_ = 0; rp_ < REP_FOX; ++rp_) { fox_phase(P, lds, tid, wid, lane); __syncthreads(); }
    } PHASE_END
    PHASE_BEGIN { EpiPlain<0> E{C, 1024, 1.f}; run_gemm(lds, A, W + W_OUT, R, 1024, 1024, E); } PHASE_END
    PHASE_BEGIN resnorm_phase(C, P.in[0], P.in[1], P.in[11] + 1024, P.in[11] + 2048, xo, A, gw, ngw, lane); PHASE_END
    layer_phases<0>(P, lds, grid, ph, xbar, ph_lo, ph_hi, W, A, B, C, xo, xo_s);
    layer_phases<1>(P, lds, grid, ph, xbar, ph_lo, ph_hi, W, A, B, C, xo, xo_s);
}

extern "C" void kernel_launch(void* const* d_in, const int* in_sizes, int n_in, void* d_out, int out_size, void* d_ws, size_t ws_size, hipStream_t stream) {
    static int grid = 0;
    if (grid == 0) {
        if (n_in != 33 || (size_t)out_size != O_END || ws_size < WS_END) { fprintf(stderr, "kernel_launch: unexpected shapes n_in %d out %d ws %zu\n", n_in, out_size, ws_size); grid = -1; return; }
        int dev = 0, cus = 0, per_cu = 0;
        hipGetDevice(&dev);
        hipDeviceGetAttribute(&cus, hipDeviceAttributeMultiprocessorCount, dev);
        if (hipFuncSetAttribute((const void*)mega_fwd, hipFuncAttributeMaxDynamicSharedMemorySize, LDS_BYTES) != hipSuccess) { fprintf(stderr, "kernel_launch: hipFuncSetAttribute failed\n"); grid = -1; return; }
        if (hipOccupancyMaxActiveBlocksPerMultiprocessor(&per_cu, (const void*)mega_fwd, 512, LDS_BYTES) != hipSuccess || per_cu < 1) { fprintf(stderr, "kernel_launch: occupancy query %d\n", per_cu); per_cu = 1; (void)hipGetLastError(); }
        grid = cus * per_cu;
    }
    if (grid < 0) return;
    Params p{};
    for (int i = 0; i < 33; ++i) p.in[i] = (const float*)d_in[i];
    p.out = (float*)d_out; p.ws = (unsigned char*)d_ws;
    int lo = 0, hi = 1000;
    void* args[] = {&p, &lo, &hi};
    hipError_t e = hipLaunchCooperativeKernel((const void*)mega_fwd, dim3(grid), dim3(512), args, LDS_BYTES, stream);
    if (e != hipSuccess) fprintf(stderr, "cooperative launch failed: %s (grid %d)\n", hipGetErrorString(e), grid);
}
```

Baseline: 7.250 ms.

## Fold RMSNorm gains into weights and apply row scale in GEMM epilogues

Pre-norm RMSNorm gains are multiplied into the transposed bf16 weights, and the per-row rstd is stored separately and applied in the following GEMM epilogue. This means the residual stream can be kept as a single bf16 buffer that doubles as GEMM input. The resnorm phases no longer write both an fp32 residual and a normalized copy, and the mixed output moves into the output buffer. The S5 scan inner loop is also batched to load eight LDS values before computing. The risk is lower precision: the residual is now held in bf16 between layers, and folding the gains before bf16 quantisation changes rounding.

```diff
diff --git a/kernel.hip b/kernel.hip
--- a/kernel.hip
+++ b/kernel.hip
@@ -210,6 +210,9 @@
                  B_VT = B_KT + (size_t)RP * 512, B_FVT = B_VT + (size_t)RP * 512, B_KTS = B_FVT + (size_t)RP * 512, B_VTS = B_KTS + 131072, B_ENDE = B_VTS + 131072;
 static_assert(B_ENDE * 2 <= 514 * MiB, "region B");
 constexpr size_t B_X2 = 129 * MiB / 2;
+constexpr size_t WS_RS = 119 * MiB;
+#define RSV ((float*)(P.ws + WS_RS))
+#define MIXED ((bf16_t*)P.out)
 constexpr int LDS_BYTES = 139264;
 
 struct Params {
@@ -220,7 +223,7 @@
 
 template <int ACT  > struct EpiPlain {
     static constexpr bool PERM = true, AFTER_DRAIN = false;
-    bf16_t* O; int ldc; float scale;
+    bf16_t* O; int ldc; float scale; const float* rs;
     __device__ __forceinline__ void operator()(const f32x4 (&acc)[2][2][4][2], const Unit& u, int wr, int wc, int fr, int fq) const {
         asm volatile("" : "+v"(fr), "+v"(fq));
         bf16_t* base = O + (size_t)(u.pm * 256 + wr * 64 + fr) * ldc + u.pn * 256 + wc * 32 + fq * 8;
@@ -229,12 +232,12 @@
 #pragma unroll
             for (int m = 0; m < 4; ++m) {
                 bf16_t* rp = base + (size_t)(ai * 128 + m * 16) * ldc;
+                const float rsc = rs ? rs[u.pm * 256 + wr * 64 + fr + ai * 128 + m * 16] * scale : scale;
 #pragma unroll
                 for (int bj = 0; bj < 2; ++bj) {
-                    f32x4 v0 = acc[ai][bj][m][0], v1 = acc[ai][bj][m][1];
+                    f32x4 v0 = acc[ai][bj][m][0] * rsc, v1 = acc[ai][bj][m][1] * rsc;
                     if (ACT == 1) { v0.x = fmaxf(v0.x, 0.f); v0.y = fmaxf(v0.y, 0.f); v0.z = fmaxf(v0.z, 0.f); v0.w = fmaxf(v0.w, 0.f); v0 = v0 * v0;
                                     v1.x = fmaxf(v1.x, 0.f); v1.y = fmaxf(v1.y, 0.f); v1.z = fmaxf(v1.z, 0.f); v1.w = fmaxf(v1.w, 0.f); v1 = v1 * v1; }
-                    else { v0 = v0 * scale; v1 = v1 * scale; }
                     u32x4 w; w.x = pk2(v0.x, v0.y); w.y = pk2(v0.z, v0.w); w.z = pk2(v1.x, v1.y); w.w = pk2(v1.z, v1.w);
                     *(u32x4*)(rp + bj * 128) = w;
                 }
@@ -299,7 +302,7 @@
     static constexpr bool PERM = false, AFTER_DRAIN = false;
     bf16_t* B;
     bf16_t* fks; bf16_t* fvts;
-    float* out; const float* rope; const float* bfox;
+    float* out; const float* rope; const float* bfox; const float* rs;
     __device__ __forceinline__ void operator()(const f32x4 (&acc)[2][2][4][2], const Unit& u, int wr, int wc, int fr, int fq) const {
         asm volatile("" : "+v"(fr), "+v"(fq));
         switch (u.pn >> 1) {
@@ -321,12 +324,13 @@
                 const int b = samp ? (rr >> 5) : (row >> 13);
                 const int t = samp ? (rr & 31) : (row & 8191);
                 const int pos = samp ? PAST + t : t;
+                const float rsc = rs[row];
 #pragma unroll
                 for (int bj = 0; bj < 2; ++bj)
 #pragma unroll
                     for (int n = 0; n < 2; ++n) {
                         const int sec = (pn & 1) * 256 + bj * 128 + wc * 32 + n * 16 + fq * 4;
-                        f32x4 v = acc[ai][bj][m][n];
+                        f32x4 v = acc[ai][bj][m][n] * rsc;
                         if constexpr (sect <= 1) {
                             const int hd = sec >> 7, w = sec & 127, i0 = w >> 1;
                             const f32x4 cs = *(const f32x4*)(rope + ((size_t)pos * 64 + i0) * 2);
@@ -396,7 +400,7 @@
     }
 };
 
-__device__ __forceinline__ void wtrans(const float* __restrict__ src, int K, int Ns, bf16_t* dst, int Nd, int mode, int gtid, int gsz) {
+__device__ __forceinline__ void wtrans(const float* __restrict__ src, int K, int Ns, bf16_t* dst, int Nd, int mode, int gtid, int gsz, const float* gk = nullptr) {
     const int items = Nd * (K >> 3);
     for (int it = gtid; it < items; it += gsz) {
         const int n = it % Nd, k0 = (it / Nd) << 3;
@@ -405,6 +409,7 @@
         else if (mode == 2) { col = ((n >> 7) & 1) * 1024 + (n >> 8) * 128 + (n & 127); }
         const float* s = src + (size_t)k0 * Ns + (z ? 0 : col);
         float v0 = s[0], v1 = s[(size_t)Ns], v2 = s[2 * (size_t)Ns], v3 = s[3 * (size_t)Ns], v4 = s[4 * (size_t)Ns], v5 = s[5 * (size_t)Ns], v6 = s[6 * (size_t)Ns], v7 = s[7 * (size_t)Ns];
+        if (gk) { const f32x4 ga_ = *(const f32x4*)(gk + k0), gb_ = *(const f32x4*)(gk + k0 + 4); v0 *= ga_.x; v1 *= ga_.y; v2 *= ga_.z; v3 *= ga_.w; v4 *= gb_.x; v5 *= gb_.y; v6 *= gb_.z; v7 *= gb_.w; }
         u32x4 o; o.x = pk2(v0, v1); o.y = pk2(v2, v3); o.z = pk2(v4, v5); o.w = pk2(v6, v7);
         if (z) o = (u32x4){0u, 0u, 0u, 0u};
         *(u32x4*)(dst + (size_t)n * K + k0) = o;
@@ -433,13 +438,25 @@
 #pragma unroll
     for (int j = 0; j < 4; ++j) { const f32x4 gg = ((const f32x4*)g)[lane + 64 * j]; const f32x4 o = v[j] * rstd * gg; u32x2 w; w.x = pk2(o.x, o.y); w.y = pk2(o.z, o.w); ((u32x2*)orow)[lane + 64 * j] = w; }
 }
+__device__ __forceinline__ void cvt_row(const float* xr, bf16_t* orow, float* rs, int lane) {
+    f32x4 v[4]; float s = 0.f;
+#pragma unroll
+    for (int j = 0; j < 4; ++j) { v[j] = ((const f32x4*)xr)[lane + 64 * j]; s += (v[j].x * v[j].x + v[j].y * v[j].y) + (v[j].z * v[j].z + v[j].w * v[j].w); }
+    const float rstd = rsqrtf(wave_sum(s) * (1.f / 1024.f) + EPS);
+#pragma unroll
+    for (int j = 0; j < 4; ++j) { u32x2 w; w.x = pk2(v[j].x, v[j].y); w.y = pk2(v[j].z, v[j].w); ((u32x2*)orow)[lane + 64 * j] = w; }
+    if (lane == 0) *rs = rstd;
+}
 struct RnRow { f32x4 x[4]; u32x2 m[4]; };
-__device__ __forceinline__ void rn_load(RnRow& r, const bf16_t* mix, const float* xp, const float* xs, int row, int lane) {
-    const float* xr = row < RP ? xp + (size_t)row * 1024 : xs + (size_t)(row - RP) * 1024;
-#pragma unroll
-    for (int j = 0; j < 4; ++j) { r.x[j] = __builtin_nontemporal_load((const f32x4*)xr + lane + 64 * j); r.m[j] = __builtin_nontemporal_load((const u32x2*)(mix + (size_t)row * 1024) + lane + 64 * j); }
-}
-__device__ __forceinline__ void rn_proc(const RnRow& r, const float* ga, const float* gb, float* xout, bf16_t* h, int row, int lane) {
+template <int IN> __device__ __forceinline__ void rn_load(RnRow& r, const bf16_t* mix, const float* xp, const float* xs, const bf16_t* xb, int row, int lane) {
+#pragma unroll
+    for (int j = 0; j < 4; ++j) {
+        if (IN == 0) { const float* xr = row < RP ? xp + (size_t)row * 1024 : xs + (size_t)(row - RP) * 1024; r.x[j] = __builtin_nontemporal_load((const f32x4*)xr + lane + 64 * j); }
+        else { const u32x2 w = *((const u32x2*)(xb + (size_t)row * 1024) + lane + 64 * j); r.x[j] = (f32x4){bflo(w.x), bfhi(w.x), bflo(w.y), bfhi(w.y)}; }
+        r.m[j] = __builtin_nontemporal_load((const u32x2*)(mix + (size_t)row * 1024) + lane + 64 * j);
+    }
+}
+template <int OUT> __device__ __forceinline__ void rn_proc(const RnRow& r, const float* ga, bf16_t* xb, float* rs, float* yout, int row, int lane) {
     f32x4 xv[4], mv[4]; float s = 0.f;
 #pragma unroll
     for (int j = 0; j < 4; ++j) {
@@ -453,25 +470,22 @@
     for (int j = 0; j < 4; ++j) {
         const f32x4 gg = ((const f32x4*)ga)[lane + 64 * j];
         xv[j] = r.x[j] + mv[j] * rm * gg;
-        ((f32x4*)(xout + (size_t)row * 1024))[lane + 64 * j] = xv[j];
+        if (OUT == 1) ((f32x4*)(yout + (size_t)row * 1024))[lane + 64 * j] = xv[j];
+        else { u32x2 w; w.x = pk2(xv[j].x, xv[j].y); w.y = pk2(xv[j].z, xv[j].w); ((u32x2*)(xb + (size_t)row * 1024))[lane + 64 * j] = w; }
         s2 += (xv[j].x * xv[j].x + xv[j].y * xv[j].y) + (xv[j].z * xv[j].z + xv[j].w * xv[j].w);
     }
-    if (gb) {
-        const float rx = rsqrtf(wave_sum(s2) * (1.f / 1024.f) + EPS);
-#pragma unroll
-        for (int j = 0; j < 4; ++j) { const f32x4 gg = ((const f32x4*)gb)[lane + 64 * j]; const f32x4 o = xv[j] * rx * gg; u32x2 w; w.x = pk2(o.x, o.y); w.y = pk2(o.z, o.w); ((u32x2*)(h + (size_t)row * 1024))[lane + 64 * j] = w; }
-    }
-}
-__device__ __forceinline__ void resnorm_phase(const bf16_t* mix, const float* xp, const float* xs, const float* ga, const float* gb, float* xout, bf16_t* h, int gw, int ngw, int lane) {
+    if (OUT == 0) { const float rx = rsqrtf(wave_sum(s2) * (1.f / 1024.f) + EPS); if (lane == 0) rs[row] = rx; }
+}
+template <int IN, int OUT> __device__ __forceinline__ void resnorm_phase(const bf16_t* mix, const float* xp, const float* xs, bf16_t* xb, const float* ga, float* rs, float* yout, int gw, int ngw, int lane) {
     int row = gw * 2;
     if (row >= R) return;
     RnRow a0, a1, b0, b1;
-    rn_load(a0, mix, xp, xs, row, lane); rn_load(a1, mix, xp, xs, row + 1, lane);
+    rn_load<IN>(a0, mix, xp, xs, xb, row, lane); rn_load<IN>(a1, mix, xp, xs, xb, row + 1, lane);
     for (;;) {
         const int nrow = row + ngw * 2;
         const bool more = nrow < R;
-        if (more) { rn_load(b0, mix, xp, xs, nrow, lane); rn_load(b1, mix, xp, xs, nrow + 1, lane); }
-        rn_proc(a0, ga, gb, xout, h, row, lane); rn_proc(a1, ga, gb, xout, h, row + 1, lane);
+        if (more) { rn_load<IN>(b0, mix, xp, xs, xb, nrow, lane); rn_load<IN>(b1, mix, xp, xs, xb, nrow + 1, lane); }
+        rn_proc<OUT>(a0, ga, xb, rs, yout, row, lane); rn_proc<OUT>(a1, ga, xb, rs, yout, row + 1, lane);
         if (!more) break;
         a0 = b0; a1 = b1; row = nrow;
     }
@@ -592,7 +606,7 @@
         const float t2 = red[256 + i] + red[320 + i] + red[384 + i] + red[448 + i];
         const float mu = t1 * (1.f / 128.f), var = fmaxf(t2 * (1.f / 128.f) - mu * mu, 0.f), rstd = rsqrtf(var + EPS);
         const float* gw = P.in[14] + hd * 128;
-        bf16_t* mixed = (bf16_t*)(P.ws + WS_A);
+        bf16_t* mixed = MIXED;
 #pragma unroll
         for (int g = 0; g < 4; ++g) {
             const int e = 32 * et + 8 * g + 4 * hh;
@@ -687,7 +701,7 @@
 }
 __device__ __forceinline__ void fox_phase(const Params& P, LAS unsigned char* lds, int tid, int wid, int lane) {
     const bf16_t* B = (const bf16_t*)(P.ws + WS_B);
-    bf16_t* mixed = (bf16_t*)(P.ws + WS_A);
+    bf16_t* mixed = MIXED;
     for (int it = blockIdx.x; it < 1024 + 64; it += gridDim.x) {
         if (it < 1024) {
             const int bh = it >> 4, pi = it & 15, b = bh >> 3, hd = bh & 7;
@@ -806,12 +820,21 @@
             *(LAS f32x2*)(wl + tok * 528 + (32 + l32) * 8) = (f32x2){d1[r], d3[r]};
         }
         LDSBAR();
-#pragma unroll 8
-        for (int t = 0; t < 32; ++t) {
-            const f32x2 bu = *(LAS f32x2*)(wl + t * 528 + lane * 8);
-            const float nr = a.x * xr - a.y * xi + bu.x, ni = a.x * xi + a.y * xr + bu.y;
-            xr = nr; xi = ni;
-            if (outp) { asm volatile("" ::: "memory"); *(LAS float*)(wl + t * 528 + lane * 4) = __uint_as_float(pk2(xr, xi)); }
+#pragma unroll
+        for (int t0 = 0; t0 < 32; t0 += 8) {
+            f32x2 bu[8]; float xo_[8];
+#pragma unroll
+            for (int k = 0; k < 8; ++k) bu[k] = *(LAS f32x2*)(wl + (t0 + k) * 528 + lane * 8);
+            LDSBAR();
+#pragma unroll
+            for (int k = 0; k < 8; ++k) {
+                const float nr = a.x * xr - a.y * xi + bu[k].x, ni = a.x * xi + a.y * xr + bu[k].y;
+                xr = nr; xi = ni; xo_[k] = __uint_as_float(pk2(xr, xi));
+            }
+            if (outp) {
+#pragma unroll
+                for (int k = 0; k < 8; ++k) *(LAS float*)(wl + (t0 + k) * 528 + lane * 4) = xo_[k];
+            }
         }
         LDSBAR();
         if (outp) {
@@ -865,16 +888,16 @@
     const int gtid = blockIdx.x * 512 + tid, gsz = gridDim.x * 512;
     const int gw = blockIdx.x * 8 + wid, ngw = gridDim.x * 8;
     bf16_t* W = (bf16_t*)(P.ws + WS_W);
-    wtrans(P.in[12], 1024, 3592, W + W_AB, 3840, 1, gtid, gsz);
+    wtrans(P.in[12], 1024, 3592, W + W_AB, 3840, 1, gtid, gsz, P.in[11]);
     wtrans(P.in[15], 1024, 1024, W + W_OUT, 1024, 0, gtid, gsz);
-    wtrans(P.in[16], 1024, 1024, W + W_INC, 1024, 0, gtid, gsz);
+    wtrans(P.in[16], 1024, 1024, W + W_INC, 1024, 0, gtid, gsz, P.in[11] + 6144);
     wtrans(P.in[25], 1024, 2048, W + W_GLU, 2048, 2, gtid, gsz);
     for (int l = 0; l < 2; ++l) {
-        wtrans(P.in[27] + (size_t)l * 1048576, 1024, 1024, W + W_XQ + (size_t)l * 1048576, 1024, 0, gtid, gsz);
+        wtrans(P.in[27] + (size_t)l * 1048576, 1024, 1024, W + W_XQ + (size_t)l * 1048576, 1024, 0, gtid, gsz, P.in[11] + l * 6144 + 2048);
         wtrans(P.in[28] + (size_t)l * 1048576, 1024, 1024, W + W_XKV + (size_t)l * 2097152, 1024, 0, gtid, gsz);
         wtrans(P.in[29] + (size_t)l * 1048576, 1024, 1024, W + W_XKV + (size_t)l * 2097152 + 1048576, 1024, 0, gtid, gsz);
         wtrans(P.in[30] + (size_t)l * 1048576, 1024, 1024, W + W_XO + (size_t)l * 1048576, 1024, 0, gtid, gsz);
-        wtrans(P.in[31] + (size_t)l * 4194304, 1024, 4096, W + W_UP + (size_t)l * 4194304, 4096, 0, gtid, gsz);
+        wtrans(P.in[31] + (size_t)l * 4194304, 1024, 4096, W + W_UP + (size_t)l * 4194304, 4096, 0, gtid, gsz, P.in[11] + l * 6144 + 4096);
         wtrans(P.in[32] + (size_t)l * 4194304, 4096, 1024, W + W_DN + (size_t)l * 4194304, 1024, 0, gtid, gsz);
     }
     {
@@ -932,7 +955,7 @@
     {
         bf16_t* H = (bf16_t*)(P.ws + WS_A); bf16_t* MEMN = (bf16_t*)(P.ws + WS_MEMN);
         for (int row = gw; row < R + 4096; row += ngw) {
-            if (row < R) { const float* xr = row < RP ? P.in[0] + (size_t)row * 1024 : P.in[1] + (size_t)(row - RP) * 1024; norm_row(xr, P.in[11], H + (size_t)row * 1024, lane); }
+            if (row < R) { const float* xr = row < RP ? P.in[0] + (size_t)row * 1024 : P.in[1] + (size_t)(row - RP) * 1024; cvt_row(xr, H + (size_t)row * 1024, (float*)(P.ws + WS_RS) + row, lane); }
             else { const int q = row - R, l = q >> 11, r = q & 2047; norm_row(P.in[10] + (size_t)r * 1024, P.in[26] + l * 1024, MEMN + (size_t)q * 1024, lane); }
         }
     }
@@ -1062,19 +1085,19 @@
 template <int layer> __device__ __forceinline__ void layer_phases(const Params& P, LAS unsigned char* lds, cg::grid_group& grid, int& ph, const XcdBarrier& xbar, int ph_lo, int ph_hi, bf16_t* W, bf16_t* A, bf16_t* B, bf16_t* C, float* xo, float* xo_s) {
         const float* nw = P.in[11] + layer * 6144;
         if constexpr (layer == 1) {
-            PHASE_BEGIN { EpiPlain<0> E{B, 1024, 1.f}; run_gemm(lds, A, W + W_INC, R, 1024, 1024, E); } PHASE_END
+            PHASE_BEGIN { EpiPlain<0> E{B, 1024, 1.f, RSV}; run_gemm(lds, A, W + W_INC, R, 1024, 1024, E); } PHASE_END
             PHASE_BEGIN for (int rp_ = 0; rp_ < REP_S5; ++rp_) s5_phase(P, lds, 1, wid, lane); PHASE_END
             PHASE_BEGIN for (int rp_ = 0; rp_ < REP_S5; ++rp_) s5_phase(P, lds, 2, wid, lane); PHASE_END
             PHASE_BEGIN { EpiGlu E{C}; run_gemm(lds, B + B_X2, W + W_GLU, R, 2048, 1024, E); } PHASE_END
-            PHASE_BEGIN resnorm_phase(C, xo, xo_s, nw + 1024, nw + 2048, xo, A, gw, ngw, lane); PHASE_END
-        }
-        PHASE_BEGIN { EpiPlain<0> E{B, 1024, 0.0625f * LOG2E}; run_gemm(lds, A, W + W_XQ + (size_t)layer * 1048576, R, 1024, 1024, E); } PHASE_END
+            PHASE_BEGIN resnorm_phase<1, 0>(C, nullptr, nullptr, A, nw + 1024, RSV, nullptr, gw, ngw, lane); PHASE_END
+        }
+        PHASE_BEGIN { EpiPlain<0> E{B, 1024, 0.0625f * LOG2E, RSV}; run_gemm(lds, A, W + W_XQ + (size_t)layer * 1048576, R, 1024, 1024, E); } PHASE_END
         PHASE_BEGIN for (int rp_ = 0; rp_ < REP_XA; ++rp_) xattn_phase(P, lds, layer, tid, wid, lane); PHASE_END
-        PHASE_BEGIN { EpiPlain<0> E{C, 1024, 1.f}; run_gemm(lds, B + B_X2, W + W_XO + (size_t)layer * 1048576, R, 1024, 1024, E); } PHASE_END
-        PHASE_BEGIN resnorm_phase(C, xo, xo_s, nw + 3072, nw + 4096, xo, A, gw, ngw, lane); PHASE_END
-        PHASE_BEGIN { EpiPlain<1> E{B, 4096, 1.f}; run_gemm(lds, A, W + W_UP + (size_t)layer * 4194304, R, 4096, 1024, E); } PHASE_END
-        PHASE_BEGIN { EpiPlain<0> E{C, 1024, 1.f}; run_gemm(lds, B, W + W_DN + (size_t)layer * 4194304, R, 1024, 4096, E); } PHASE_END
-        PHASE_BEGIN resnorm_phase(C, xo, xo_s, nw + 5120, layer == 0 ? nw + 6144 : nullptr, xo, A, gw, ngw, lane); PHASE_END
+        PHASE_BEGIN { EpiPlain<0> E{C, 1024, 1.f, nullptr}; run_gemm(lds, B + B_X2, W + W_XO + (size_t)layer * 1048576, R, 1024, 1024, E); } PHASE_END
+        PHASE_BEGIN resnorm_phase<1, 0>(C, nullptr, nullptr, A, nw + 3072, RSV, nullptr, gw, ngw, lane); PHASE_END
+        PHASE_BEGIN { EpiPlain<1> E{B, 4096, 1.f, RSV}; run_gemm(lds, A, W + W_UP + (size_t)layer * 4194304, R, 4096, 1024, E); } PHASE_END
+        PHASE_BEGIN { EpiPlain<0> E{C, 1024, 1.f, nullptr}; run_gemm(lds, B, W + W_DN + (size_t)layer * 4194304, R, 1024, 4096, E); } PHASE_END
+        PHASE_BEGIN { if constexpr (layer == 0) resnorm_phase<1, 0>(C, nullptr, nullptr, A, nw + 5120, RSV, nullptr, gw, ngw, lane); else resnorm_phase<1, 1>(C, nullptr, nullptr, A, nw + 5120, nullptr, xo, gw, ngw, lane); } PHASE_END
     }
 __global__ void __launch_bounds__(512) mega_fwd(Params P, int ph_lo, int ph_hi) {
     extern __shared__ __attribute__((aligned(16))) unsigned char lds_raw[];
@@ -1095,7 +1118,7 @@
 
     PHASE_BEGIN for (int rp_ = 0; rp_ < REP_PRO; ++rp_) prologue(P, tid, wid, lane); PHASE_END
     PHASE_BEGIN {
-        EpiAB E{B, (bf16_t*)(P.ws + WS_FKS), (bf16_t*)(P.ws + WS_FVTS), P.out, (const float*)(P.ws + WS_ROPE), P.in[13]};
+        EpiAB E{B, (bf16_t*)(P.ws + WS_FKS), (bf16_t*)(P.ws + WS_FVTS), P.out, (const float*)(P.ws + WS_ROPE), P.in[13], RSV};
         run_gemm(lds, A, W + W_AB, R, 3840, 1024, E);
         for (int l = 0; l < 2; ++l) {
             EpiMemKV E2{P.out + O_MK, P.out + O_MV, (bf16_t*)(P.ws + WS_MEMK), (bf16_t*)(P.ws + WS_MEMVT), l};
@@ -1111,8 +1134,8 @@
         __syncthreads();
         for (int rp_ = 0; rp_ < REP_FOX; ++rp_) { fox_phase(P, lds, tid, wid, lane); __syncthreads(); }
     } PHASE_END
-    PHASE_BEGIN { EpiPlain<0> E{C, 1024, 1.f}; run_gemm(lds, A, W + W_OUT, R, 1024, 1024, E); } PHASE_END
-    PHASE_BEGIN resnorm_phase(C, P.in[0], P.in[1], P.in[11] + 1024, P.in[11] + 2048, xo, A, gw, ngw, lane); PHASE_END
+    PHASE_BEGIN { EpiPlain<0> E{C, 1024, 1.f, nullptr}; run_gemm(lds, MIXED, W + W_OUT, R, 1024, 1024, E); } PHASE_END
+    PHASE_BEGIN resnorm_phase<0, 0>(C, P.in[0], P.in[1], A, P.in[11] + 1024, RSV, nullptr, gw, ngw, lane); PHASE_END
     layer_phases<0>(P, lds, grid, ph, xbar, ph_lo, ph_hi, W, A, B, C, xo, xo_s);
     layer_phases<1>(P, lds, grid, ph, xbar, ph_lo, ph_hi, W, A, B, C, xo, xo_s);
 }
```

New measurement: 6.818 ms. 1.06x faster.
